# Optimization experiments

Measured on AMD Instinct MI355X. Metric: run time of the kernel, lower is better.

## Reference

```python
"""One inference step (DEPTH layers) of a hybrid streaming encoder trunk.

Each layer is a single pre-RMSNorm mixer sub-layer with two parallel token-mixer
branches (Griffin-style gated merge), then a Gemma-3n style per-layer input
embedding add. A final RMSNorm closes the trunk.

  u = RMSNorm(x)
  [xl | gl | xp | gp | ml | mp] = u @ W_in   (one combined input projection)
  branch A (RG-LRU, width D_LRU=D_MODEL): causal depthwise conv (width 4) on xl ->
      RG-LRU recurrence -> * SiLU(gl)
  branch B (multi-scale pooling, width D_POOL in 4 groups): trailing causal mean over
      2/4/8/16 frames minus the frame itself -> per-group linear map 128->256 (D_MODEL
      wide) -> per-channel scale -> * SiLU(gp)
  merged = sigmoid(ml) * A + sigmoid(mp) * B ;  x = x + merged @ W_out
  x = x + sigmoid(RMSNorm(x) @ W_pg) * (p[i] @ W_pe)

Inputs:
  x_prompt   (BATCH, SEQ, D_MODEL)          first SEQ frames of new streams (positions 0..SEQ-1)
  x_sample   (DEC_BATCH, DEC_SEQ, D_MODEL)  next frames of running streams (positions PAST_LEN..)
  p_prompt   (DEPTH, BATCH, SEQ, D_PLE)     per-layer input embeddings, prompt group
  p_sample   (DEPTH, DEC_BATCH, DEC_SEQ, D_PLE)
  state_conv (DEPTH, DEC_BATCH, CONV_W-1, D_LRU)   last 3 pre-conv rows of the RG-LRU branch
  state_lru  (DEPTH, DEC_BATCH, D_LRU)             RG-LRU hidden state
  state_pool (DEPTH, DEC_BATCH, POOL_STATE, D_POOL) last 15 pooling-input rows
  + weights (leading DEPTH axis except final_norm)

Returns the tuple
  (y_prompt          (BATCH, SEQ, D_MODEL),
   y_sample          (DEC_BATCH, DEC_SEQ, D_MODEL),
   new_conv_prompt   (DEPTH, BATCH, CONV_W-1, D_LRU),
   new_lru_prompt    (DEPTH, BATCH, D_LRU),
   new_pool_prompt   (DEPTH, BATCH, POOL_STATE, D_POOL),
   new_conv_sample   (DEPTH, DEC_BATCH, CONV_W-1, D_LRU),
   new_lru_sample    (DEPTH, DEC_BATCH, D_LRU),
   new_pool_sample   (DEPTH, DEC_BATCH, POOL_STATE, D_POOL))
"""
import jax, jax.numpy as jnp
from jax import lax

D_MODEL = 1024
BATCH = 16
SEQ = 2048
DEPTH = 1
DEC_BATCH = 32
DEC_SEQ = 32
PAST_LEN = 2048

D_LRU = D_MODEL
N_LRU_HEADS = 16
LRU_BLOCK = D_LRU // N_LRU_HEADS
LRU_C = 8.0
CONV_W = 4
POOL_WINDOWS = (2, 4, 8, 16)
N_POOL_GROUPS = len(POOL_WINDOWS)
D_POOL = D_MODEL // 2
POOL_GROUP = D_POOL // N_POOL_GROUPS
POOL_OUT_GROUP = D_MODEL // N_POOL_GROUPS
POOL_STATE = max(POOL_WINDOWS) - 1
D_PLE = 256
EPS = 1e-6
SPLITS = (D_LRU, 2 * D_LRU, 2 * D_LRU + D_POOL, 2 * D_LRU + D_POOL + D_MODEL,
          2 * D_LRU + D_POOL + 2 * D_MODEL)
IN_COLS = 2 * D_LRU + D_POOL + 3 * D_MODEL


def rmsnorm(x, g):
    xf = x.astype(jnp.float32)
    y = xf * lax.rsqrt(jnp.mean(xf * xf, axis=-1, keepdims=True) + EPS)
    return (y * g.astype(jnp.float32)).astype(x.dtype)


def causal_conv(x, state, w, b):
    T = x.shape[1]
    z = jnp.concatenate([state.astype(x.dtype), x], axis=1)
    y = sum(z[:, k:k + T] * w[k] for k in range(CONV_W)) + b
    return y, z[:, -(CONV_W - 1):]


def rg_lru(x, h0, pos0, w_a, b_a, w_i, b_i, lam):
    B, T, _ = x.shape
    xb = x.reshape(B, T, N_LRU_HEADS, LRU_BLOCK)
    r = jax.nn.sigmoid(jnp.einsum('bthi,hij->bthj', xb, w_a).reshape(B, T, D_LRU) + b_a)
    i = jax.nn.sigmoid(jnp.einsum('bthi,hij->bthj', xb, w_i).reshape(B, T, D_LRU) + b_i)
    log_a = -LRU_C * r.astype(jnp.float32) * jax.nn.softplus(-lam.astype(jnp.float32))
    a = jnp.exp(log_a)
    mult = jnp.sqrt(-jnp.expm1(2.0 * log_a))
    pos = (pos0 + jnp.arange(T))[None, :, None]
    mult = jnp.where(pos == 0, 1.0, mult)
    bterm = mult * (i.astype(jnp.float32) * x.astype(jnp.float32))
    bterm = bterm.at[:, 0].add(a[:, 0] * h0.astype(jnp.float32))

    def combine(left, right):
        a1, b1 = left
        a2, b2 = right
        return a1 * a2, a2 * b1 + b2

    _, h = lax.associative_scan(combine, (a, bterm), axis=1)
    return h.astype(x.dtype), h[:, -1].astype(h0.dtype)


def multi_pool(x, state, pos0):
    B, T, _ = x.shape
    z_raw = jnp.concatenate([state.astype(x.dtype), x], axis=1)
    z = z_raw.astype(jnp.float32)
    c = jnp.concatenate([jnp.zeros((B, 1, D_POOL), jnp.float32), jnp.cumsum(z, axis=1)], axis=1)
    pos = pos0 + jnp.arange(T)
    outs = []
    for g, w in enumerate(POOL_WINDOWS):
        sl = slice(g * POOL_GROUP, (g + 1) * POOL_GROUP)
        end = c[:, POOL_STATE + 1:POOL_STATE + 1 + T, sl]
        start = c[:, POOL_STATE + 1 - w:POOL_STATE + 1 - w + T, sl]
        cnt = jnp.minimum(w, pos + 1).astype(jnp.float32)[None, :, None]
        outs.append((end - start) / cnt - z[:, POOL_STATE:, sl])
    pooled = jnp.concatenate(outs, axis=-1).astype(x.dtype)
    return pooled, z_raw[:, -POOL_STATE:].astype(state.dtype)


def mixer_layer(x, p, conv_s, lru_s, pool_s, pos0, norm_mix, w_in, conv_w, conv_b,
                w_rg_a, b_rg_a, w_rg_i, b_rg_i, lru_lambda, w_pool, b_pool, pool_scale,
                w_out, norm_ple, w_ple_gate, w_ple):
    B, T, _ = x.shape
    u = rmsnorm(x, norm_mix)
    proj = u @ w_in
    xl, gl, xp, gp, ml, mp = jnp.split(proj, SPLITS, axis=-1)
    xc, new_conv = causal_conv(xl, conv_s, conv_w, conv_b)
    h, new_lru = rg_lru(xc, lru_s, pos0, w_rg_a, b_rg_a, w_rg_i, b_rg_i, lru_lambda)
    lru_out = h * jax.nn.silu(gl)
    pooled, new_pool = multi_pool(xp, pool_s, pos0)
    pg = jnp.einsum('btgi,gij->btgj', pooled.reshape(B, T, N_POOL_GROUPS, POOL_GROUP), w_pool) + b_pool
    pool_out = pg.reshape(B, T, D_MODEL) * pool_scale * jax.nn.silu(gp)
    merged = jax.nn.sigmoid(ml) * lru_out + jax.nn.sigmoid(mp) * pool_out
    x = x + merged @ w_out
    gate = jax.nn.sigmoid(rmsnorm(x, norm_ple) @ w_ple_gate)
    x = x + gate * (p @ w_ple)
    return x, new_conv, new_lru, new_pool


def setup_inputs(seed: int = 0) -> dict:
    key = jax.random.key(seed)
    ks = jax.random.split(key, 32)
    f32 = jnp.float32
    nrm = lambda k, shape, s: jax.random.normal(k, shape, f32) * s
    a0 = jax.random.uniform(ks[13], (DEPTH, D_LRU), f32, 0.9, 0.999)
    s = a0 ** (1.0 / LRU_C)
    lru_lambda = jnp.log(s) - jnp.log1p(-s)
    return {
        "x_prompt": nrm(ks[0], (BATCH, SEQ, D_MODEL), 1.0),
        "x_sample": nrm(ks[1], (DEC_BATCH, DEC_SEQ, D_MODEL), 1.0),
        "p_prompt": nrm(ks[2], (DEPTH, BATCH, SEQ, D_PLE), 1.0),
        "p_sample": nrm(ks[3], (DEPTH, DEC_BATCH, DEC_SEQ, D_PLE), 1.0),
        "state_conv": nrm(ks[4], (DEPTH, DEC_BATCH, CONV_W - 1, D_LRU), 1.0),
        "state_lru": nrm(ks[5], (DEPTH, DEC_BATCH, D_LRU), 0.5),
        "state_pool": nrm(ks[6], (DEPTH, DEC_BATCH, POOL_STATE, D_POOL), 1.0),
        "norm_mix": 1.0 + nrm(ks[7], (DEPTH, D_MODEL), 0.05),
        "w_in": nrm(ks[8], (DEPTH, D_MODEL, IN_COLS), D_MODEL ** -0.5),
        "conv_w": nrm(ks[9], (DEPTH, CONV_W, D_LRU), CONV_W ** -0.5),
        "conv_b": nrm(ks[10], (DEPTH, D_LRU), 0.02),
        "w_rg_a": nrm(ks[11], (DEPTH, N_LRU_HEADS, LRU_BLOCK, LRU_BLOCK), LRU_BLOCK ** -0.5),
        "b_rg_a": nrm(ks[12], (DEPTH, D_LRU), 0.02),
        "w_rg_i": nrm(ks[14], (DEPTH, N_LRU_HEADS, LRU_BLOCK, LRU_BLOCK), LRU_BLOCK ** -0.5),
        "b_rg_i": nrm(ks[15], (DEPTH, D_LRU), 0.02),
        "lru_lambda": lru_lambda,
        "w_pool": nrm(ks[16], (DEPTH, N_POOL_GROUPS, POOL_GROUP, POOL_OUT_GROUP), POOL_GROUP ** -0.5),
        "b_pool": nrm(ks[17], (DEPTH, N_POOL_GROUPS, POOL_OUT_GROUP), 0.02),
        "pool_scale": 1.0 + nrm(ks[18], (DEPTH, D_MODEL), 0.1),
        "w_out": nrm(ks[19], (DEPTH, D_MODEL, D_MODEL), D_MODEL ** -0.5),
        "norm_ple": 1.0 + nrm(ks[20], (DEPTH, D_MODEL), 0.05),
        "w_ple_gate": nrm(ks[21], (DEPTH, D_MODEL, D_MODEL), D_MODEL ** -0.5),
        "w_ple": nrm(ks[22], (DEPTH, D_PLE, D_MODEL), D_PLE ** -0.5),
        "final_norm": 1.0 + nrm(ks[23], (D_MODEL,), 0.05),
    }


def reference(x_prompt, x_sample, p_prompt, p_sample, state_conv, state_lru, state_pool,
              norm_mix, w_in, conv_w, conv_b, w_rg_a, b_rg_a, w_rg_i, b_rg_i, lru_lambda,
              w_pool, b_pool, pool_scale, w_out, norm_ple, w_ple_gate, w_ple, final_norm):
    dt = x_prompt.dtype
    bp = x_prompt.shape[0]
    hp, hs = x_prompt, x_sample
    conv_p_l, lru_p_l, pool_p_l = [], [], []
    conv_s_l, lru_s_l, pool_s_l = [], [], []
    for i in range(DEPTH):
        wts = (norm_mix[i], w_in[i], conv_w[i], conv_b[i], w_rg_a[i], b_rg_a[i], w_rg_i[i],
               b_rg_i[i], lru_lambda[i], w_pool[i], b_pool[i], pool_scale[i], w_out[i],
               norm_ple[i], w_ple_gate[i], w_ple[i])
        hp, cp, lp, pp = mixer_layer(
            hp, p_prompt[i],
            jnp.zeros((bp, CONV_W - 1, D_LRU), dt),
            jnp.zeros((bp, D_LRU), state_lru.dtype),
            jnp.zeros((bp, POOL_STATE, D_POOL), dt),
            0, *wts)
        hs, cs, ls, ps = mixer_layer(
            hs, p_sample[i], state_conv[i], state_lru[i], state_pool[i],
            PAST_LEN, *wts)
        conv_p_l.append(cp); lru_p_l.append(lp); pool_p_l.append(pp)
        conv_s_l.append(cs); lru_s_l.append(ls); pool_s_l.append(ps)
    y_prompt = rmsnorm(hp, final_norm)
    y_sample = rmsnorm(hs, final_norm)
    return (y_prompt, y_sample,
            jnp.stack(conv_p_l, 0), jnp.stack(lru_p_l, 0), jnp.stack(pool_p_l, 0),
            jnp.stack(conv_s_l, 0), jnp.stack(lru_s_l, 0), jnp.stack(pool_s_l, 0))
```

## Files before the change

kernel.hip:

```cpp
#include <hip/hip_runtime.h>
#include <hip/hip_cooperative_groups.h>
#include <cstdio>
#include <cstdint>
namespace cg = cooperative_groups;

#define LAS __attribute__((address_space(3)))
typedef unsigned short bf16_t;
typedef short bf16x8 __attribute__((ext_vector_type(8)));
typedef float f32x4 __attribute__((ext_vector_type(4)));
typedef float f32x2 __attribute__((ext_vector_type(2)));
typedef unsigned u32x4 __attribute__((ext_vector_type(4)));
typedef unsigned u32x2 __attribute__((ext_vector_type(2)));

constexpr int D = 1024, SEQ = 2048, NB = 16, DB = 32, DS = 32;
constexpr int NP = NB * SEQ;
constexpr int NS = DB * DS;
constexpr int M = NP + NS;
constexpr int INC = 5632, DPLE = 256, DPOOL = 512;
constexpr int C_XL = 0, C_GL = 1024, C_XP = 2048, C_GP = 2560, C_ML = 3584, C_MP = 4608;
constexpr int PC = 3584, P_XL = 0, P_XP = 1024, P_FL = 1536, P_FP = 2560;
constexpr float EPS = 1e-6f;
constexpr int PAST = 2048;

constexpr size_t MiB = 1u << 20;
constexpr size_t WS_CTL = 0, CTL_ZERO_BYTES = 32 * 1024;
constexpr size_t WS_WIN = 1 * MiB;
constexpr size_t WS_WOUT = 12 * MiB;
constexpr size_t WS_WPG = 14 * MiB;
constexpr size_t WS_WPE = 16 * MiB;
constexpr size_t WS_WRA = 16 * MiB + 512 * 1024;
constexpr size_t WS_WRI = WS_WRA + 128 * 1024;
constexpr size_t WS_WPOOL = WS_WRI + 128 * 1024;
constexpr size_t WS_PB = 17 * MiB;
constexpr size_t WS_U = 34 * MiB;
constexpr size_t WS_MERGED = 340 * MiB;
constexpr size_t WS_C7 = 104 * MiB;
constexpr size_t WS_RS = 103 * MiB;
constexpr size_t WS_SS2 = 100 * MiB;
constexpr size_t WS_SS3 = 103 * MiB;
constexpr size_t WS_PROJ = 106 * MiB;
constexpr size_t WS_X2B = WS_PROJ;
constexpr size_t WS_PE = WS_PROJ + 66 * MiB;
constexpr size_t WS_GPRE = WS_PROJ + 132 * MiB;
constexpr size_t WS_END = 469 * MiB;
static_assert(WS_PROJ + (size_t)M * PC * 2 <= WS_END, "ws map");

constexpr size_t O_Y = 0;
constexpr size_t O_CONV_P = (size_t)M * D;
constexpr size_t O_LRU_P = O_CONV_P + (size_t)NB * 3 * D;
constexpr size_t O_POOL_P = O_LRU_P + (size_t)NB * D;
constexpr size_t O_CONV_S = O_POOL_P + (size_t)NB * 15 * DPOOL;
constexpr size_t O_LRU_S = O_CONV_S + (size_t)DB * 3 * D;
constexpr size_t O_POOL_S = O_LRU_S + (size_t)DB * D;
constexpr size_t O_END = O_POOL_S + (size_t)DB * 15 * DPOOL;

#ifndef REP_P0
#define REP_P0 1
#endif
#ifndef REP_P1
#define REP_P1 1
#endif
#ifndef REP_P2
#define REP_P2 1
#endif
#ifndef REP_P3
#define REP_P3 1
#endif
constexpr int NWAVES = 8;
constexpr int LDS_BYTES = 147456;

namespace pg8 {
constexpr int BM = 256, BK = 64, HALF = 128, HTB = HALF * BK * 2, STAGE_BYTES = 8 * HTB, NXCD = 8, WGM = 8;
__host__ __device__ __forceinline__ int lds_byte(int r, int c) { const int st = (r >> 4) * 2 + (c >> 5), rr = r & 15, cc = c & 31, ob = rr * 64 + cc * 2; return st * 1024 + (ob ^ (((ob >> 9) & 1) << 5)); }
__host__ __device__ __forceinline__ void stage_rc(int b, int& R, int& C) { const int st = b / 1024, sb = b % 1024, swz = sb ^ (((sb >> 9) & 1) << 5); R = (st >> 1) * 16 + swz / 64; C = (st & 1) * 32 + (swz % 64) / 2; }
__host__ __device__ __forceinline__ int perm32(int rho) { const int n = rho >> 4, i = rho & 15; return 8 * (i >> 2) + 4 * n + (i & 3); }

struct Unit { int pm, pn, hoff, half; };
struct Gemm { const bf16_t* A; const bf16_t* Bt; int M, N, K; };

struct StaticOrder {
    int nM, nN, nwg, G, c;
    __host__ __device__ void init(int M_, int N_, int G_, int c_) { nM = M_ / BM; nN = N_ / BM; nwg = nM * nN; G = G_; c = c_; }
    __host__ __device__ bool next(int i, Unit& u) const {
        const long L = (long)i * G + c; if (L >= nwg) return false;
        int wgid = (int)L; { const int q = nwg / NXCD, r = nwg % NXCD, xcd = wgid % NXCD, off = wgid / NXCD; wgid = (xcd < r ? xcd * (q + 1) : r * (q + 1) + (xcd - r) * q) + off; }
        const int nig = WGM * nN, gid = wgid / nig, fm = gid * WGM, gsz = (nM - fm) < WGM ? (nM - fm) : WGM;
        u.pm = fm + ((wgid % nig) % gsz); u.pn = (wgid % nig) / gsz; u.hoff = 0; u.half = 0; return true;
    }
    __device__ __forceinline__ void a_ready(const Unit&) const {}
    __device__ __forceinline__ void done(const Unit&) const {}
};

typedef __bf16 bf16x2_n __attribute__((ext_vector_type(2)));
__device__ __forceinline__ unsigned cvt_pk_bf16(float lo, float hi) { const f32x2 v = {lo, hi}; return __builtin_bit_cast(unsigned, __builtin_convertvector(v, bf16x2_n)); }

struct EpiBf16 {
    static constexpr bool PERM = true, AFTER_DRAIN = false;
    bf16_t* O; int ldc;
    template <bool HM> __device__ __forceinline__ void init(f32x4 (&acc)[2][2][4][2], const Unit&, int, int, int, int) const {
#pragma unroll
        for (int a = 0; a < 2; ++a)
#pragma unroll
            for (int b = 0; b < 2; ++b)
#pragma unroll
                for (int m = 0; m < 4; ++m)
#pragma unroll
                    for (int n = 0; n < 2; ++n) acc[a][b][m][n] = (f32x4){0.f, 0.f, 0.f, 0.f};
    }
    template <bool HM> __device__ __forceinline__ void store(const f32x4 (&acc)[2][2][4][2], const Unit& u, int wr, int wc, int fr, int fq) const {
        const int row0 = u.pm * BM + u.hoff + wr * 64 + fr; const int col0 = u.pn * BM + wc * 32 + 8 * fq;
#pragma unroll
        for (int ai = 0; ai < 2; ++ai) if (!(HM && ai == 1 && u.half))
#pragma unroll
            for (int m = 0; m < 4; ++m) { bf16_t* rowp = O + (size_t)(row0 + ai * HALF + m * 16) * ldc + col0;
#pragma unroll
                for (int bj = 0; bj < 2; ++bj) { const f32x4 v0 = acc[ai][bj][m][0], v1 = acc[ai][bj][m][1];
                    u32x4 w; w.x = cvt_pk_bf16(v0[0], v0[1]); w.y = cvt_pk_bf16(v0[2], v0[3]); w.z = cvt_pk_bf16(v1[0], v1[1]); w.w = cvt_pk_bf16(v1[2], v1[3]);
                    *(u32x4*)(rowp + bj * HALF) = w; } }
    }
};
struct EpiProj {
    static constexpr bool PERM = true, AFTER_DRAIN = false;
    bf16_t* O;
    template <bool HM> __device__ __forceinline__ void init(f32x4 (&acc)[2][2][4][2], const Unit&, int, int, int, int) const {
#pragma unroll
        for (int a = 0; a < 2; ++a)
#pragma unroll
            for (int b = 0; b < 2; ++b)
#pragma unroll
                for (int m = 0; m < 4; ++m)
#pragma unroll
                    for (int n = 0; n < 2; ++n) acc[a][b][m][n] = (f32x4){0.f, 0.f, 0.f, 0.f};
    }
    static __device__ __forceinline__ unsigned gate2pk(float ga, float gb, float ma, float mb) {
        const f32x2 g = (f32x2){ga, gb}; const f32x2 t = g * -1.44269504088896341f;
        const f32x2 dg = (f32x2){__builtin_amdgcn_exp2f(t[0]), __builtin_amdgcn_exp2f(t[1])} + 1.0f, dm = (f32x2){__builtin_amdgcn_exp2f(ma), __builtin_amdgcn_exp2f(mb)} + 1.0f;
        const f32x2 den = dg * dm; const f32x2 f = g * (f32x2){__builtin_amdgcn_rcpf(den[0]), __builtin_amdgcn_rcpf(den[1])};
        return cvt_pk_bf16(f[0], f[1]);
    }
    template <bool HM> __device__ __forceinline__ void store(const f32x4 (&acc)[2][2][4][2], const Unit& u, int wr, int wc, int fr, int fq) const {
        const int row0 = u.pm * BM + u.hoff + wr * 64 + fr;
        if (u.pn < 4) {
            bf16_t* base = O + (size_t)M * P_XL + ((size_t)(4 * u.pn + (wc >> 1)) * M + row0) * 64 + 32 * (wc & 1) + 8 * fq;
#pragma unroll
            for (int ai = 0; ai < 2; ++ai) if (!(HM && ai == 1 && u.half))
#pragma unroll
                for (int m = 0; m < 4; ++m)
#pragma unroll
                    for (int bj = 0; bj < 2; ++bj) { const f32x4 v0 = acc[ai][bj][m][0], v1 = acc[ai][bj][m][1];
                        u32x4 w; w.x = cvt_pk_bf16(v0[0], v0[1]); w.y = cvt_pk_bf16(v0[2], v0[3]); w.z = cvt_pk_bf16(v1[0], v1[1]); w.w = cvt_pk_bf16(v1[2], v1[3]);
                        __builtin_nontemporal_store(w, (u32x4*)(base + ((size_t)(2 * bj) * M + ai * HALF + m * 16) * 64)); }
        } else if (u.pn < 6) {
            bf16_t* base = O + (size_t)M * P_XP + ((size_t)(2 * (u.pn - 4)) * M + row0) * 128 + 32 * wc + 8 * fq;
#pragma unroll
            for (int ai = 0; ai < 2; ++ai) if (!(HM && ai == 1 && u.half))
#pragma unroll
                for (int m = 0; m < 4; ++m)
#pragma unroll
                    for (int bj = 0; bj < 2; ++bj) { const f32x4 v0 = acc[ai][bj][m][0], v1 = acc[ai][bj][m][1];
                        u32x4 w; w.x = cvt_pk_bf16(v0[0], v0[1]); w.y = cvt_pk_bf16(v0[2], v0[3]); w.z = cvt_pk_bf16(v1[0], v1[1]); w.w = cvt_pk_bf16(v1[2], v1[3]);
                        __builtin_nontemporal_store(w, (u32x4*)(base + ((size_t)bj * M + ai * HALF + m * 16) * 128)); }
        } else {
            const int q = u.pn - 6;
            bf16_t* base = O + (size_t)M * (P_FL + (q >> 3) * 1024) + ((size_t)(2 * (q & 7) + (wc >> 1)) * M + row0) * 64 + 32 * (wc & 1) + 8 * fq;
#pragma unroll
            for (int ai = 0; ai < 2; ++ai) if (!(HM && ai == 1 && u.half))
#pragma unroll
                for (int m = 0; m < 4; ++m) {
                    const f32x4 g0 = acc[ai][0][m][0], g1 = acc[ai][0][m][1], m0 = acc[ai][1][m][0], m1 = acc[ai][1][m][1];
                    u32x4 w; w.x = gate2pk(g0[0], g0[1], m0[0], m0[1]); w.y = gate2pk(g0[2], g0[3], m0[2], m0[3]);
                    w.z = gate2pk(g1[0], g1[1], m1[0], m1[1]); w.w = gate2pk(g1[2], g1[3], m1[2], m1[3]);
                    __builtin_nontemporal_store(w, (u32x4*)(base + (size_t)(ai * HALF + m * 16) * 64)); }
        }
    }
};
struct EpiRes1 {
    static constexpr bool PERM = true, AFTER_DRAIN = false;
    const bf16_t* U; const float* rs; bf16_t* x2b; float* ss;
    template <bool HM> __device__ __forceinline__ void init(f32x4 (&acc)[2][2][4][2], const Unit& u, int wr, int wc, int fr, int fq) const {
        const bf16_t* ub = U + (size_t)(u.pm * BM + u.hoff) * D + u.pn * BM;
        const unsigned loff = (unsigned)((wr * 64 + fr) * D + wc * 32 + 8 * fq);
        const float* rsb = rs + u.pm * BM + u.hoff + wr * 64 + fr;
        if (HM && u.half) {
#pragma unroll
            for (int b = 0; b < 2; ++b)
#pragma unroll
                for (int m = 0; m < 4; ++m)
#pragma unroll
                    for (int n = 0; n < 2; ++n) acc[1][b][m][n] = (f32x4){0.f, 0.f, 0.f, 0.f};
        }
#pragma unroll
        for (int ai = 0; ai < 2; ++ai) if (!(HM && ai == 1 && u.half))
#pragma unroll
            for (int m = 0; m < 4; ++m) { const bf16_t* rb = ub + (ai * HALF + m * 16) * D; const float r = rsb[ai * HALF + m * 16];
#pragma unroll
                for (int bj = 0; bj < 2; ++bj) { const u32x4 w = __builtin_nontemporal_load((const u32x4*)(rb + loff + bj * HALF));
                    acc[ai][bj][m][0] = (f32x4){__uint_as_float(w.x << 16) * r, __uint_as_float(w.x & 0xffff0000u) * r, __uint_as_float(w.y << 16) * r, __uint_as_float(w.y & 0xffff0000u) * r};
                    acc[ai][bj][m][1] = (f32x4){__uint_as_float(w.z << 16) * r, __uint_as_float(w.z & 0xffff0000u) * r, __uint_as_float(w.w << 16) * r, __uint_as_float(w.w & 0xffff0000u) * r}; } }
    }
    template <bool HM> __device__ __forceinline__ void store(const f32x4 (&acc)[2][2][4][2], const Unit& u, int wr, int wc, int fr, int fq) const {
        const int row0 = u.pm * BM + u.hoff + wr * 64 + fr, col0 = u.pn * BM + wc * 32 + 8 * fq;
#pragma unroll
        for (int ai = 0; ai < 2; ++ai) if (!(HM && ai == 1 && u.half))
#pragma unroll
            for (int m = 0; m < 4; ++m) { const int row = row0 + ai * HALF + m * 16; const size_t off = (size_t)row * D + col0; float s = 0.f;
#pragma unroll
                for (int bj = 0; bj < 2; ++bj) { const f32x4 v0 = acc[ai][bj][m][0], v1 = acc[ai][bj][m][1];
                    s += ((v0[0] * v0[0] + v0[1] * v0[1]) + (v0[2] * v0[2] + v0[3] * v0[3])) + ((v1[0] * v1[0] + v1[1] * v1[1]) + (v1[2] * v1[2] + v1[3] * v1[3]));
                    u32x4 w; w.x = cvt_pk_bf16(v0[0], v0[1]); w.y = cvt_pk_bf16(v0[2], v0[3]); w.z = cvt_pk_bf16(v1[0], v1[1]); w.w = cvt_pk_bf16(v1[2], v1[3]);
                    *(u32x4*)(x2b + off + bj * HALF) = w; }
                s += __shfl_xor(s, 16); s += __shfl_xor(s, 32);
                if (fq == 0) ss[(size_t)row * 16 + u.pn * 4 + wc] = s; }
    }
};
struct PanelOrder {
    int c;
    __device__ __forceinline__ bool next(int i, Unit& u) const {
        if (i < 2) { const int xcd = c & 7, slot = c >> 3; u.pm = 64 * i + 8 * xcd + (slot & 7); u.pn = slot >> 3; u.hoff = 0; u.half = 0; return true; }
        return false;
    }
    __device__ __forceinline__ void a_ready(const Unit&) const {}
    __device__ __forceinline__ void done(const Unit&) const {}
};
struct TailOrder {
    int nN, c, count;
    __device__ __forceinline__ bool next(int i, Unit& u) const {
        if (i == 0 && c < count) { const int fu = c >> 1; u.pm = 128 + fu / nN; u.pn = fu % nN; u.hoff = (c & 1) * HALF; u.half = 1; return true; }
        return false;
    }
    __device__ __forceinline__ void a_ready(const Unit&) const {}
    __device__ __forceinline__ void done(const Unit&) const {}
};
struct PanelTail {
    int c;
    __device__ __forceinline__ bool next(int i, Unit& u) const {
        if (i < 2) { const int xcd = c & 7, slot = c >> 3; u.pm = 64 * i + 8 * xcd + (slot & 7); u.pn = slot >> 3; u.hoff = 0; u.half = 0; return true; }
        if (i == 2 && c < 32) { const int fu = c >> 1; u.pm = 128 + (fu >> 2); u.pn = fu & 3; u.hoff = (c & 1) * HALF; u.half = 1; return true; }
        return false;
    }
    __device__ __forceinline__ void a_ready(const Unit&) const {}
    __device__ __forceinline__ void done(const Unit&) const {}
};
struct PeA {
    int c;
    __device__ __forceinline__ bool next(int i, Unit& u) const {
        if (i == 0 && c >= 32) { const int cc = c - 32, xcd = cc & 7, slot = cc >> 3; u.pm = 8 * xcd + (slot & 7); u.pn = slot >> 3; u.hoff = 0; u.half = 0; return true; }
        return false;
    }
    __device__ __forceinline__ void a_ready(const Unit&) const {}
    __device__ __forceinline__ void done(const Unit&) const {}
};
struct PeB {
    int c;
    static __device__ __forceinline__ void unit_of(int id, Unit& u) { const int i = id >> 8, cc = id & 255, xcd = cc & 7, slot = cc >> 3; u.pm = 64 * i + 8 * xcd + (slot & 7); u.pn = slot >> 3; u.hoff = 0; u.half = 0; }
    __device__ __forceinline__ bool next(int i, Unit& u) const {
        if (c < 32) return false;
        if (i == 0) { unit_of(224 + (c - 32), u); return true; }
        if (i == 1 && c < 96) { unit_of(448 + (c - 32), u); return true; }
        if (i == 1 && c >= 96 && c < 128) { const int t = c - 96, fu = t >> 1; u.pm = 128 + (fu >> 2); u.pn = fu & 3; u.hoff = (t & 1) * HALF; u.half = 1; return true; }
        return false;
    }
    __device__ __forceinline__ void a_ready(const Unit&) const {}
    __device__ __forceinline__ void done(const Unit&) const {}
};
template <class Epi, class Sched, bool ALIGN_EPI = false, bool SP2 = false, bool HALFM = false>
__device__ __forceinline__ void gemm_phase(LAS unsigned char* lds, const Gemm g, const Sched& S, const Epi& E, const int wave_s) {
    int tid; { int l; asm volatile("v_mbcnt_lo_u32_b32 %0, -1, 0\n\tv_mbcnt_hi_u32_b32 %0, -1, %0" : "=v"(l)); tid = wave_s * 64 + l; }
    const int wid = __builtin_amdgcn_readfirstlane(tid >> 6), lane = tid & 63, wr = wid >> 2, wc = wid & 3, fr = lane & 15, fq = lane >> 4;
    const int K = g.K, nt = K / BK;
    unsigned voffA[2], voffB[2];
#pragma unroll
    for (int i = 0; i < 2; ++i) { int R, C; stage_rc(tid * 16 + i * 8192, R, C); const int Rb = Epi::PERM ? ((R & ~31) + perm32(R & 31)) : R;
        voffA[i] = (unsigned)(R * K + C) * 2u; voffB[i] = (unsigned)(Rb * K + C) * 2u; }
    const size_t kstep = (size_t)(BK * 2);
    const size_t hstep = (size_t)HALF * K * 2;
    const size_t tstep = 2 * hstep;
    const unsigned ldsw = (unsigned)wid * 1024u;
    const int aoff = lds_byte(wr * 64 + fr, fq * 8), boff = lds_byte(wc * 32 + fr, fq * 8);
#define PG8_SA(b, h) (((b) * 2 + (h)) * HTB)
#define PG8_SB(b, h) ((4 + (b) * 2 + (h)) * HTB)
#define PG8_STAGE(bufoff, gbase, voff) do { _Pragma("unroll") for (int _i = 0; _i < 2; ++_i) \
        __builtin_amdgcn_global_load_lds((const unsigned*)((const char*)(gbase) + (voff)[_i]), (LAS unsigned*)(lds + (bufoff) + ldsw + _i * 8192), 16, 0, 0); } while (0)
#define PG8_LDA(dst, b, h) do { _Pragma("unroll") for (int m = 0; m < 4; ++m) _Pragma("unroll") for (int k = 0; k < 2; ++k) dst[m][k] = *(const LAS bf16x8*)(lds + PG8_SA(b, h) + aoff + m * 2048 + k * 1024); } while (0)
#define PG8_LDB(dst, b, h) do { _Pragma("unroll") for (int n = 0; n < 2; ++n) _Pragma("unroll") for (int k = 0; k < 2; ++k) dst[n][k] = *(const LAS bf16x8*)(lds + PG8_SB(b, h) + boff + n * 2048 + k * 1024); } while (0)
#define PG8_MMA(ai, bj, At, Bt) do { __builtin_amdgcn_s_setprio(1); _Pragma("unroll") for (int m = 0; m < 4; ++m) _Pragma("unroll") for (int n = 0; n < 2; ++n) _Pragma("unroll") for (int k = 0; k < 2; ++k) \
        acc[ai][bj][m][n] = __builtin_amdgcn_mfma_f32_16x16x32_bf16(Bt[n][k], At[m][k], acc[ai][bj][m][n], 0, 0, 0); __builtin_amdgcn_s_setprio(0); } while (0)
#define PG8_WAIT_V(n) asm volatile("s_waitcnt vmcnt(" #n ")" ::: "memory")
#define PG8_WAIT_L(n) asm volatile("s_waitcnt lgkmcnt(" #n ")" ::: "memory")
#define PG8_BAR __builtin_amdgcn_s_barrier()
#define PG8_SCHED __builtin_amdgcn_sched_barrier(0)
    static_assert(!HALFM || SP2, "half-M units are implemented for the SP2 loop only");
    Unit cur{0, 0, 0, 0}, nxt{0, 0, 0, 0}; int ui = 0;
    if (!S.next(0, cur)) return;
    f32x4 acc[2][2][4][2];
    E.template init<HALFM>(acc, cur, wr, wc, fr, fq);
    bf16x8 At[4][2], B0[2][2], B1[2][2];
    bool chalf = HALFM && cur.half != 0; size_t cahs = chalf ? 0 : hstep;
    const char* cA = (const char*)g.A + (size_t)cur.pm * tstep + (HALFM ? (size_t)cur.hoff * K * 2 : 0); const char* cB = (const char*)g.Bt + (size_t)cur.pn * tstep;
    S.a_ready(cur);
    if constexpr (SP2) {
        PG8_STAGE(PG8_SB(0, 0), cB, voffB); PG8_STAGE(PG8_SB(0, 1), cB + hstep, voffB); PG8_STAGE(PG8_SA(0, 0), cA, voffA); PG8_STAGE(PG8_SA(0, 1), cA + cahs, voffA);
        if (wr == 1) PG8_BAR;
        PG8_WAIT_V(2); PG8_BAR;
        PG8_STAGE(PG8_SB(1, 0), cB + kstep, voffB); PG8_STAGE(PG8_SA(1, 0), cA + kstep, voffA); PG8_STAGE(PG8_SB(1, 1), cB + hstep + kstep, voffB);
        PG8_WAIT_V(6); PG8_BAR;
    } else {
        PG8_STAGE(PG8_SB(0, 0), cB, voffB); PG8_STAGE(PG8_SA(0, 0), cA, voffA); PG8_STAGE(PG8_SB(0, 1), cB + hstep, voffB); PG8_STAGE(PG8_SA(0, 1), cA + cahs, voffA);
        if (wr == 1) PG8_BAR;
        PG8_WAIT_V(4); PG8_BAR;
        PG8_STAGE(PG8_SB(1, 0), cB + kstep, voffB); PG8_STAGE(PG8_SA(1, 0), cA + kstep, voffA); PG8_STAGE(PG8_SB(1, 1), cB + hstep + kstep, voffB);
        PG8_WAIT_V(6); PG8_BAR;
    }
    for (;;) {
        const bool has_next = S.next(ui + 1, nxt);
        const bool nhalf = HALFM && has_next && nxt.half != 0; const size_t nahs = has_next ? (nhalf ? 0 : hstep) : cahs;
        const char* nA = has_next ? (const char*)g.A + (size_t)nxt.pm * tstep + (HALFM ? (size_t)nxt.hoff * K * 2 : 0) : cA; const char* nB = has_next ? (const char*)g.Bt + (size_t)nxt.pn * tstep : cB;
        for (int t = 0; t < nt; t += 2) {
            const bool last = (t == nt - 2);
            const char* a1 = cA + (size_t)(t + 1) * kstep;
            const char* a2 = last ? nA : cA + (size_t)(t + 2) * kstep; const char* b2 = last ? nB : cB + (size_t)(t + 2) * kstep;
            const char* a3 = a2 + kstep; const char* b3 = b2 + kstep; const size_t ahs2 = last ? nahs : cahs;
            if (last && has_next) S.a_ready(nxt);
            if constexpr (SP2) {
            PG8_LDB(B0, 0, 0); PG8_LDB(B1, 0, 1); PG8_SCHED; PG8_LDA(At, 0, 0); PG8_STAGE(PG8_SA(1, 1), a1 + cahs, voffA);
            PG8_WAIT_V(8); PG8_WAIT_L(0); PG8_BAR; PG8_MMA(0, 0, At, B0); PG8_MMA(0, 1, At, B1); PG8_BAR; PG8_SCHED;
            if (!chalf) PG8_LDA(At, 0, 1); PG8_STAGE(PG8_SB(0, 0), b2, voffB); PG8_STAGE(PG8_SB(0, 1), b2 + hstep, voffB); PG8_STAGE(PG8_SA(0, 0), a2, voffA);
            PG8_WAIT_V(8); PG8_WAIT_L(0); PG8_BAR; if (!chalf) { PG8_MMA(1, 0, At, B0); PG8_MMA(1, 1, At, B1); } PG8_BAR; PG8_SCHED;
            PG8_LDB(B0, 1, 0); PG8_LDB(B1, 1, 1); PG8_SCHED; PG8_LDA(At, 1, 0); PG8_STAGE(PG8_SA(0, 1), a2 + ahs2, voffA);
            PG8_WAIT_V(8); PG8_WAIT_L(0); PG8_BAR; PG8_MMA(0, 0, At, B0); PG8_MMA(0, 1, At, B1); PG8_BAR; PG8_SCHED;
            if (!chalf) PG8_LDA(At, 1, 1); PG8_STAGE(PG8_SB(1, 0), b3, voffB); PG8_STAGE(PG8_SB(1, 1), b3 + hstep, voffB); PG8_STAGE(PG8_SA(1, 0), a3, voffA);
            PG8_WAIT_V(8); PG8_WAIT_L(0); PG8_BAR; if (!chalf) { PG8_MMA(1, 0, At, B0); PG8_MMA(1, 1, At, B1); } PG8_BAR; PG8_SCHED;
            } else {
            PG8_LDB(B0, 0, 0); PG8_SCHED; PG8_LDA(At, 0, 0); PG8_STAGE(PG8_SA(1, 1), a1 + cahs, voffA);
            PG8_WAIT_L(8); PG8_BAR; PG8_WAIT_L(0); PG8_MMA(0, 0, At, B0); PG8_BAR; PG8_SCHED;
            PG8_LDB(B1, 0, 1); PG8_STAGE(PG8_SB(0, 0), b2, voffB);
            PG8_BAR; PG8_WAIT_L(0); PG8_MMA(0, 1, At, B1); PG8_BAR;
            PG8_LDA(At, 0, 1); PG8_STAGE(PG8_SA(0, 0), a2, voffA);
            PG8_BAR; PG8_WAIT_L(0); PG8_MMA(1, 0, At, B0); PG8_BAR; PG8_SCHED;
            PG8_STAGE(PG8_SB(0, 1), b2 + hstep, voffB);
            PG8_WAIT_V(6); PG8_BAR; PG8_MMA(1, 1, At, B1); PG8_BAR;
            PG8_LDB(B0, 1, 0); PG8_SCHED; PG8_LDA(At, 1, 0); PG8_STAGE(PG8_SA(0, 1), a2 + ahs2, voffA);
            PG8_WAIT_L(8); PG8_BAR; PG8_WAIT_L(0); PG8_MMA(0, 0, At, B0); PG8_BAR; PG8_SCHED;
            PG8_LDB(B1, 1, 1); PG8_STAGE(PG8_SB(1, 0), b3, voffB);
            PG8_BAR; PG8_WAIT_L(0); PG8_MMA(0, 1, At, B1); PG8_BAR;
            PG8_LDA(At, 1, 1); PG8_STAGE(PG8_SA(1, 0), a3, voffA);
            PG8_BAR; PG8_WAIT_L(0); PG8_MMA(1, 0, At, B0); PG8_BAR; PG8_SCHED;
            PG8_STAGE(PG8_SB(1, 1), b3 + hstep, voffB);
            PG8_WAIT_V(6); PG8_BAR; PG8_MMA(1, 1, At, B1); PG8_BAR;
            }
        }
        if constexpr (ALIGN_EPI) { if (wr == 0) PG8_BAR; }
        E.template store<HALFM>(acc, cur, wr, wc, fr, fq); S.done(cur);
        if (!has_next) break;
        E.template init<HALFM>(acc, nxt, wr, wc, fr, fq);
        cur = nxt; cA = nA; cB = nB; ++ui; chalf = nhalf; cahs = nahs;
        if constexpr (ALIGN_EPI) { if (wr == 1) PG8_BAR; }
    }
    PG8_WAIT_V(0);
    if constexpr (!ALIGN_EPI) { if (wr == 0) PG8_BAR; }
    PG8_BAR;
#undef PG8_SA
#undef PG8_SB
#undef PG8_STAGE
#undef PG8_LDA
#undef PG8_LDB
#undef PG8_MMA
#undef PG8_WAIT_V
#undef PG8_WAIT_L
#undef PG8_BAR
#undef PG8_SCHED
}
}

__device__ __forceinline__ int lane_id_asm() { int l; asm volatile("v_mbcnt_lo_u32_b32 %0, -1, 0\n\tv_mbcnt_hi_u32_b32 %0, -1, %0" : "=v"(l)); return l; }
__device__ __forceinline__ int opaque_tid(int wave_s) { return wave_s * 64 + lane_id_asm(); }
#define LDS_WAIT() asm volatile("s_waitcnt lgkmcnt(0)" ::: "memory")
__device__ __forceinline__ unsigned f2bf(float f) { unsigned u = __float_as_uint(f); return (u + 0x7fffu + ((u >> 16) & 1u)) >> 16; }
__device__ __forceinline__ unsigned pk2(float lo, float hi) { return pg8::cvt_pk_bf16(lo, hi); }
__device__ __forceinline__ float bf2f(bf16_t v) { return __uint_as_float(((unsigned)v) << 16); }
__device__ __forceinline__ float dpp_add(float v, const int ctrl_is) {
    return v;
}
template <int CTRL> __device__ __forceinline__ float dpp_mov(float v) { return __int_as_float(__builtin_amdgcn_update_dpp(0, __float_as_int(v), CTRL, 0xf, 0xf, true)); }
__device__ __forceinline__ float wave_sum(float v) {
    v += dpp_mov<0xB1>(v);
    v += dpp_mov<0x4E>(v);
    v += dpp_mov<0x141>(v);
    v += dpp_mov<0x140>(v);
    v += __shfl_xor(v, 16); v += __shfl_xor(v, 32);
    return v;
}
__device__ __forceinline__ float fexp(float x) { return __builtin_amdgcn_exp2f(x * 1.44269504088896341f); }
__device__ __forceinline__ float sigm(float x) { return __builtin_amdgcn_rcpf(1.0f + fexp(-x)); }
typedef __bf16 bf16x2_t __attribute__((ext_vector_type(2)));
__device__ __forceinline__ unsigned cvt_pk_native(float lo, float hi) { const f32x2 v = {lo, hi}; return __builtin_bit_cast(unsigned, __builtin_convertvector(v, bf16x2_t)); }
__device__ __forceinline__ unsigned short f2bf_hw(float x) { return (unsigned short)pg8::cvt_pk_bf16(x, x); }
__device__ __forceinline__ float one_minus_exp(float x, float e) {
    const float p = -x * (1.0f + x * (0.5f + x * (1.0f / 6.0f + x * (1.0f / 24.0f + x * (1.0f / 120.0f + x * (1.0f / 720.0f))))));
    const float q = 1.0f - e * e;
    return x > -0.25f ? p : q;
}

namespace mx {
constexpr int XS = 144;
constexpr int PS = 272;
constexpr int L_XLR = 0;
constexpr int L_XPR = L_XLR + 144 * XS;
constexpr int L_FL = L_XPR + 144 * PS;
constexpr int L_FP = L_FL + 64 * XS;
constexpr int L_AX = L_FP + 64 * XS;
constexpr int L_AP = L_AX + 2 * 64 * XS;
constexpr int L_OUT = L_AP + 2 * 64 * PS;
constexpr int L_COMP = L_OUT + 64 * XS;
constexpr int L_CARRY = L_COMP + 512;
constexpr int L_END = L_CARRY + 512;
static_assert(L_END <= LDS_BYTES - 256, "mixer LDS map");

#define MX_BAR() do { asm volatile("s_waitcnt lgkmcnt(0)" ::: "memory"); __builtin_amdgcn_s_barrier(); asm volatile("" ::: "memory"); } while (0)

__device__ __forceinline__ float ldbf(const LAS unsigned char* p) { return __uint_as_float(((unsigned)*(const LAS unsigned short*)p) << 16); }
typedef short v4s __attribute__((ext_vector_type(4)));

struct MixP {
    const bf16_t* proj; bf16_t* merged; float* out;
    const float* state_conv; const float* state_lru; const float* state_pool;
    const float* conv_w; const float* conv_b; const float* b_rg_a; const float* b_rg_i; const float* lru_lambda; const float* b_pool; const float* pool_scale;
    const bf16_t* wt_ra; const bf16_t* wt_ri; const bf16_t* wt_pool;
};
struct MixC {
    bf16x8 wfa[2], wfi[2], wfp[4];
    float cw0, cw1, cw2, cw3, cb, ba, bi, c7, bp;
    int hf, fq, fr, nmt, Tc, wave;
    const LAS unsigned char* pxl;
    LAS unsigned char* paxw;
    const LAS unsigned char* paxr;
    const LAS unsigned char* papr;
    const LAS unsigned char* pfl;
    LAS unsigned char* pout;
    bf16x8 bandA; int W;
    const LAS unsigned char* ptr;
    LAS unsigned char* papw;
    LAS unsigned char* pcomp; LAS unsigned char* pcarry;
};
struct MixS2 { float av[2][4], bv[2][4], fl[2][4], pl[2][4], PA[2], PB[2], TA[2], TB[2], AW, BW; };

template <int CB, int PAR>
__device__ __forceinline__ void mixer_s1(const MixC& C, const int posc, float (&xc)[2][4]) {
    const int hf = C.hf;
    unsigned short xr[2][7];
#pragma unroll
    for (int mi = 0; mi < 2; ++mi)
#pragma unroll
        for (int i = 0; i < 7; ++i) xr[mi][i] = *(const LAS unsigned short*)(C.pxl + (CB + 16 * mi + i - 3) * XS);
    v4s lo[4], hi[4];
#pragma unroll
    for (int nn = 0; nn < 4; ++nn) { lo[nn] = __builtin_amdgcn_ds_read_tr16_b64_v4i16((LAS v4s*)(C.ptr + (CB - 16) * PS + 32 * nn)); hi[nn] = __builtin_amdgcn_ds_read_tr16_b64_v4i16((LAS v4s*)(C.ptr + (CB - 12) * PS + 32 * nn)); }
    asm volatile("s_waitcnt lgkmcnt(0)" ::: "memory");
    bf16x8 bA = C.bandA;
    if (posc == 0 && (C.wave & 3) == 0) {
        const int cn = (C.fr + 1 < C.W) ? C.fr + 1 : C.W; const float rc = __builtin_amdgcn_rcpf((float)cn); short bw[8];
#pragma unroll
        for (int jj = 0; jj < 8; ++jj) { const int dd = C.fr + 16 - (8 * C.fq + jj); const float cf = ((dd >= 0 && dd < C.W) ? rc : 0.f) - (dd == 0 ? 1.0f : 0.f); bw[jj] = (short)f2bf_hw(cf); }
        bA = (bf16x8){bw[0], bw[1], bw[2], bw[3], bw[4], bw[5], bw[6], bw[7]};
    }
    f32x4 q[4];
#pragma unroll
    for (int nn = 0; nn < 4; ++nn) { const bf16x8 zf = (bf16x8){lo[nn][0], lo[nn][1], lo[nn][2], lo[nn][3], hi[nn][0], hi[nn][1], hi[nn][2], hi[nn][3]};
        q[nn] = __builtin_amdgcn_mfma_f32_16x16x32_bf16(bA, zf, (f32x4){0.f, 0.f, 0.f, 0.f}, 0, 0, 0); }
#pragma unroll
    for (int mi = 0; mi < 2; ++mi) if (2 * hf + mi < C.nmt) {
        float xv[7];
#pragma unroll
        for (int i = 0; i < 7; ++i) xv[i] = __uint_as_float(((unsigned)xr[mi][i]) << 16);
#pragma unroll
        for (int j = 0; j < 4; j += 2) {
            f32x2 a = (f32x2){xv[j], xv[j + 1]} * C.cw0 + C.cb;
            a = (f32x2){xv[j + 1], xv[j + 2]} * C.cw1 + a; a = (f32x2){xv[j + 2], xv[j + 3]} * C.cw2 + a; a = (f32x2){xv[j + 3], xv[j + 4]} * C.cw3 + a;
            xc[mi][j] = a[0]; xc[mi][j + 1] = a[1];
            const unsigned pk = pg8::cvt_pk_bf16(a[0], a[1]);
            *(LAS unsigned short*)(C.paxw + PAR * 64 * XS + (16 * mi + j) * XS) = (unsigned short)pk; *(LAS unsigned short*)(C.paxw + PAR * 64 * XS + (16 * mi + j + 1) * XS) = (unsigned short)(pk >> 16); }
    }
    if (16 * (C.wave & 3) < C.Tc) {
#pragma unroll
        for (int nn = 0; nn < 4; ++nn) {
            const unsigned p01 = pg8::cvt_pk_bf16(q[nn][0], q[nn][1]), p23 = pg8::cvt_pk_bf16(q[nn][2], q[nn][3]);
            LAS unsigned char* pw = C.papw + PAR * 64 * PS + 32 * nn;
            *(LAS unsigned short*)(pw) = (unsigned short)p01; *(LAS unsigned short*)(pw + PS) = (unsigned short)(p01 >> 16);
            *(LAS unsigned short*)(pw + 2 * PS) = (unsigned short)p23; *(LAS unsigned short*)(pw + 3 * PS) = (unsigned short)(p23 >> 16);
        }
    }
}

template <int PAR>
__device__ __forceinline__ void mixer_s2(const MixC& C, const int posc, const float (&xc)[2][4], MixS2& R) {
    const int hf = C.hf, fq = C.fq;
    bf16x8 afx[2][2], afp[2][4]; unsigned flr[2][4], fpr[2][4]; float LA[2], LB[2];
#pragma unroll
    for (int mi = 0; mi < 2; ++mi) {
#pragma unroll
        for (int ks = 0; ks < 2; ++ks) afx[mi][ks] = *(const LAS bf16x8*)(C.paxr + PAR * 64 * XS + 16 * mi * XS + 64 * ks);
#pragma unroll
        for (int ks = 0; ks < 4; ++ks) afp[mi][ks] = *(const LAS bf16x8*)(C.papr + PAR * 64 * PS + 16 * mi * PS + 64 * ks);
#pragma unroll
        for (int j = 0; j < 4; ++j) { flr[mi][j] = *(const LAS unsigned short*)(C.pfl + (16 * mi + j) * XS); fpr[mi][j] = *(const LAS unsigned short*)(C.pfl + (L_FP - L_FL) + (16 * mi + j) * XS); }
    }
    asm volatile("s_waitcnt lgkmcnt(0)" ::: "memory");
#pragma unroll
    for (int mi = 0; mi < 2; ++mi) {
        f32x4 accA = (f32x4){0.f, 0.f, 0.f, 0.f}, accB = accA, accP = accA;
#pragma unroll
        for (int ks = 0; ks < 2; ++ks) {
            accA = __builtin_amdgcn_mfma_f32_16x16x32_bf16(afx[mi][ks], C.wfa[ks], accA, 0, 0, 0);
            accB = __builtin_amdgcn_mfma_f32_16x16x32_bf16(afx[mi][ks], C.wfi[ks], accB, 0, 0, 0); }
#pragma unroll
        for (int ks = 0; ks < 4; ++ks) accP = __builtin_amdgcn_mfma_f32_16x16x32_bf16(afp[mi][ks], C.wfp[ks], accP, 0, 0, 0);
#pragma unroll
        for (int j = 0; j < 4; j += 2) {
            const f32x2 za = (f32x2){accA[j], accA[j + 1]} + C.ba, zi = (f32x2){accB[j], accB[j + 1]} + C.bi;
            const f32x2 da = (f32x2){__builtin_amdgcn_exp2f(za[0]), __builtin_amdgcn_exp2f(za[1])} + 1.0f, di = (f32x2){__builtin_amdgcn_exp2f(zi[0]), __builtin_amdgcn_exp2f(zi[1])} + 1.0f;
            const f32x2 r = (f32x2){__builtin_amdgcn_rcpf(da[0]), __builtin_amdgcn_rcpf(da[1])}, ig = (f32x2){__builtin_amdgcn_rcpf(di[0]), __builtin_amdgcn_rcpf(di[1])};
            const f32x2 la = r * C.c7;
            const f32x2 a = (f32x2){__builtin_amdgcn_exp2f(la[0]), __builtin_amdgcn_exp2f(la[1])};
            const f32x2 om = 1.0f - a * a;
            f32x2 mult = (f32x2){__builtin_amdgcn_sqrtf(om[0]), __builtin_amdgcn_sqrtf(om[1])};
            if (mi == 0 && j == 0) mult[0] = (posc == 0 && hf == 0 && fq == 0) ? 1.0f : mult[0];
            const f32x2 bq = mult * (ig * (f32x2){xc[mi][j], xc[mi][j + 1]});
            R.av[mi][j] = a[0]; R.av[mi][j + 1] = a[1]; R.bv[mi][j] = bq[0]; R.bv[mi][j + 1] = bq[1];
            R.fl[mi][j] = __uint_as_float(flr[mi][j] << 16); R.fl[mi][j + 1] = __uint_as_float(flr[mi][j + 1] << 16);
            const f32x2 pq = ((f32x2){accP[j], accP[j + 1]} + C.bp) * (f32x2){__uint_as_float(fpr[mi][j] << 16), __uint_as_float(fpr[mi][j + 1] << 16)};
            R.pl[mi][j] = pq[0]; R.pl[mi][j + 1] = pq[1];
        }
        const bool mv = 2 * hf + mi < C.nmt;
        LA[mi] = mv ? (R.av[mi][0] * R.av[mi][1]) * (R.av[mi][2] * R.av[mi][3]) : 1.0f;
        LB[mi] = mv ? ((R.bv[mi][0] * R.av[mi][1] + R.bv[mi][1]) * R.av[mi][2] + R.bv[mi][2]) * R.av[mi][3] + R.bv[mi][3] : 0.0f;
    }
    {
        const int fr = C.fr;
        float A0[2], A1[2], A2[2], A3[2], B0[2], B1[2], B2[2], B3[2];
#pragma unroll
        for (int mi = 0; mi < 2; ++mi) { A0[mi] = __shfl(LA[mi], fr); A1[mi] = __shfl(LA[mi], fr + 16); A2[mi] = __shfl(LA[mi], fr + 32); A3[mi] = __shfl(LA[mi], fr + 48);
            B0[mi] = __shfl(LB[mi], fr); B1[mi] = __shfl(LB[mi], fr + 16); B2[mi] = __shfl(LB[mi], fr + 32); B3[mi] = __shfl(LB[mi], fr + 48); }
#pragma unroll
        for (int mi = 0; mi < 2; ++mi) {
            const float p2a = A1[mi] * A0[mi], p2b = A1[mi] * B0[mi] + B1[mi], p3a = A2[mi] * p2a, p3b = A2[mi] * p2b + B2[mi];
            R.TA[mi] = A3[mi] * p3a; R.TB[mi] = A3[mi] * p3b + B3[mi];
            R.PA[mi] = fq == 0 ? 1.f : (fq == 1 ? A0[mi] : (fq == 2 ? p2a : p3a));
            R.PB[mi] = fq == 0 ? 0.f : (fq == 1 ? B0[mi] : (fq == 2 ? p2b : p3b));
        }
    }
    R.AW = R.TA[0] * R.TA[1]; R.BW = R.TB[0] * R.TA[1] + R.TB[1];
    if (hf == 0 && fq == 0) { *(LAS f32x2*)(C.pcomp) = (f32x2){R.AW, R.BW}; }
}

__device__ __forceinline__ void mixer_s3(const MixC& C, const int ck, const MixS2& R) {
    const int hf = C.hf, fq = C.fq;
    const float hprev = *(const LAS float*)(C.pcarry + (ck & 1) * 256);
    const f32x2 c0 = *(const LAS f32x2*)(C.pcomp);
    asm volatile("s_waitcnt lgkmcnt(0)" ::: "memory");
    const float hst = hf == 0 ? hprev : c0[0] * hprev + c0[1];
    if (hf == 1 && fq == 0) *(LAS float*)(C.pcarry + ((ck + 1) & 1) * 256) = R.AW * hst + R.BW;
#pragma unroll
    for (int mi = 0; mi < 2; ++mi) {
        const float hin = mi == 0 ? hst : R.TA[0] * hst + R.TB[0];
        const float h0 = R.av[mi][0] * (R.PA[mi] * hin + R.PB[mi]) + R.bv[mi][0], h1 = R.av[mi][1] * h0 + R.bv[mi][1], h2 = R.av[mi][2] * h1 + R.bv[mi][2], h3 = R.av[mi][3] * h2 + R.bv[mi][3];
        const f32x2 o01 = (f32x2){h0, h1} * (f32x2){R.fl[mi][0], R.fl[mi][1]} + (f32x2){R.pl[mi][0], R.pl[mi][1]}, o23 = (f32x2){h2, h3} * (f32x2){R.fl[mi][2], R.fl[mi][3]} + (f32x2){R.pl[mi][2], R.pl[mi][3]};
        const unsigned p01 = pg8::cvt_pk_bf16(o01[0], o01[1]), p23 = pg8::cvt_pk_bf16(o23[0], o23[1]);
        if (2 * hf + mi < C.nmt) {
            *(LAS unsigned short*)(C.pout + (16 * mi + 0) * XS) = (unsigned short)p01; *(LAS unsigned short*)(C.pout + (16 * mi + 1) * XS) = (unsigned short)(p01 >> 16);
            *(LAS unsigned short*)(C.pout + (16 * mi + 2) * XS) = (unsigned short)p23; *(LAS unsigned short*)(C.pout + (16 * mi + 3) * XS) = (unsigned short)(p23 >> 16); }
    }
}

__device__ __forceinline__ void mixer_item(LAS unsigned char* lds, const MixP& P, const int it, const int wave_s) {
    const int tid = opaque_tid(wave_s), lane = tid & 63, wave = __builtin_amdgcn_readfirstlane(tid >> 6), fr = lane & 15, fq = lane >> 4;
    const bool prm = it < 256;
    const int b = prm ? (it >> 4) : ((it - 256) >> 4), h = it & 15, g = h >> 2;
    const int T = prm ? SEQ : DS; const int grow0 = prm ? b * SEQ : NP + b * DS; const int pos0 = prm ? 0 : PAST;
    const int nck = (T + 63) >> 6; const int Tc = T < 64 ? T : 64; const int nmt = Tc >> 4;
    const int n = wave & 3, hf = wave >> 2;
    const int c16 = 16 * n + fr;
    const int d = h * 64 + c16;
    const int srow = tid >> 3, spc = tid & 7, xrow = tid >> 4, xpc = tid & 15;
    const int srow_c = srow < Tc ? srow : Tc - 1, xrow_c0 = xrow < Tc ? xrow : Tc - 1, xrow_c1 = (xrow + 32) < Tc ? (xrow + 32) : Tc - 1;
    MixC C;
    { const bf16_t* wa = P.wt_ra + h * 4096 + c16 * 64 + 8 * fq; const bf16_t* wi = P.wt_ri + h * 4096 + c16 * 64 + 8 * fq;
      C.wfa[0] = *(const bf16x8*)(wa); C.wfa[1] = *(const bf16x8*)(wa + 32); C.wfi[0] = *(const bf16x8*)(wi); C.wfi[1] = *(const bf16x8*)(wi + 32);
      const bf16_t* wp = P.wt_pool + g * 32768 + ((h & 3) * 64 + c16) * 128 + 8 * fq;
      C.wfp[0] = *(const bf16x8*)(wp); C.wfp[1] = *(const bf16x8*)(wp + 32); C.wfp[2] = *(const bf16x8*)(wp + 64); C.wfp[3] = *(const bf16x8*)(wp + 96); }
    C.cw0 = P.conv_w[0 * D + d]; C.cw1 = P.conv_w[1 * D + d]; C.cw2 = P.conv_w[2 * D + d]; C.cw3 = P.conv_w[3 * D + d]; C.cb = P.conv_b[d];
    C.ba = -1.44269504088896341f * P.b_rg_a[d]; C.bi = -1.44269504088896341f * P.b_rg_i[d];
    C.c7 = P.lru_lambda[d];
    C.bp = P.b_pool[g * 256 + (h & 3) * 64 + c16] * P.pool_scale[d];
    C.hf = hf; C.fq = fq; C.fr = fr; C.nmt = nmt; C.Tc = Tc; C.wave = wave;
    C.pxl = lds + L_XLR + (32 * hf + 4 * fq) * XS + c16 * 2;
    C.paxw = lds + L_AX + (32 * hf + 4 * fq) * XS + c16 * 2;
    C.paxr = lds + L_AX + (32 * hf + fr) * XS + 16 * fq;
    C.papr = lds + L_AP + (32 * hf + fr) * PS + 16 * fq;
    C.pfl = lds + L_FL + (32 * hf + 4 * fq) * XS + c16 * 2;
    C.pout = lds + L_OUT + (32 * hf + 4 * fq) * XS + c16 * 2;
    C.W = 2 << g;
    { short bw[8];
#pragma unroll
      for (int jj = 0; jj < 8; ++jj) { const int dd = fr + 16 - (8 * fq + jj); const float cf = ((dd >= 0 && dd < C.W) ? 1.0f / (float)C.W : 0.f) - (dd == 0 ? 1.0f : 0.f); bw[jj] = (short)f2bf(cf); }
      C.bandA = (bf16x8){bw[0], bw[1], bw[2], bw[3], bw[4], bw[5], bw[6], bw[7]}; }
    C.ptr = lds + L_XPR + (16 * (wave & 3) + 8 * fq + (fr >> 2)) * PS + (fr & 3) * 8 + (wave >> 2) * 128;
    C.papw = lds + L_AP + (16 * (wave & 3) + 4 * fq) * PS + ((wave >> 2) * 64 + fr) * 2;
    if (tid < 64) *(LAS unsigned*)(lds + L_XPR + tid * 4) = 0u;
    C.pcomp = lds + L_COMP + c16 * 8; C.pcarry = lds + L_CARRY + c16 * 4;
    if (hf == 0 && fq == 0) *(LAS float*)(C.pcarry) = prm ? 0.f : P.state_lru[(size_t)b * D + d];
    if (tid < 192) { const int r = tid >> 6, c = tid & 63; const float v = prm ? 0.f : P.state_conv[((size_t)b * 3 + r) * D + h * 64 + c];
        *(LAS unsigned short*)(lds + L_XLR + (13 + r) * XS + c * 2) = (unsigned short)f2bf(v); }
    for (int e = tid; e < 15 * 128; e += NWAVES * 64) { const int r = e >> 7, c = e & 127; const float v = prm ? 0.f : P.state_pool[((size_t)b * 15 + r) * DPOOL + g * 128 + c];
        *(LAS unsigned short*)(lds + L_XPR + (1 + r) * PS + c * 2) = (unsigned short)f2bf(v); }
    u32x4 hXL, hXP0, hXP1, sFL, sFP;
#define MX_LOADH(tc_) do { const int tc = (tc_) < T ? (tc_) : (nck - 1) * 64; \
        hXL = __builtin_nontemporal_load((const u32x4*)(P.proj + (size_t)M * P_XL + ((size_t)h * M + grow0 + tc + srow_c) * 64 + spc * 8)); \
        const bf16_t* px = P.proj + (size_t)M * P_XP + ((size_t)g * M + grow0 + tc) * 128 + xpc * 8; \
        hXP0 = *(const u32x4*)(px + (size_t)xrow_c0 * 128); hXP1 = *(const u32x4*)(px + (size_t)xrow_c1 * 128); } while (0)
#define MX_LOADF(tc_) do { const int tc = (tc_) < T ? (tc_) : (nck - 1) * 64; const bf16_t* pr = P.proj + ((size_t)h * M + grow0 + tc + srow_c) * 64 + spc * 8; \
        sFL = __builtin_nontemporal_load((const u32x4*)(pr + (size_t)M * P_FL)); sFP = __builtin_nontemporal_load((const u32x4*)(pr + (size_t)M * P_FP)); } while (0)
#define MX_WRITEH(NB) do { *(LAS u32x4*)(lds + L_XLR + ((NB) + srow) * XS + spc * 16) = hXL; \
        *(LAS u32x4*)(lds + L_XPR + ((NB) + xrow) * PS + xpc * 16) = hXP0; *(LAS u32x4*)(lds + L_XPR + ((NB) + xrow + 32) * PS + xpc * 16) = hXP1; \
        if ((NB) == 80) { if (srow >= 48) *(LAS u32x4*)(lds + L_XLR + (srow - 48) * XS + spc * 16) = hXL; \
                          if (xrow >= 16) *(LAS u32x4*)(lds + L_XPR + (xrow - 16) * PS + xpc * 16) = hXP1; } } while (0)
#define MX_WRITEF() do { *(LAS u32x4*)(lds + L_FL + srow * XS + spc * 16) = sFL; *(LAS u32x4*)(lds + L_FP + srow * XS + spc * 16) = sFP; } while (0)
#define MX_STORE(tc) do { if (srow < Tc) { const u32x4 o = *(const LAS u32x4*)(lds + L_OUT + srow * XS + spc * 16); \
        *(u32x4*)(P.merged + (size_t)(grow0 + (tc) + srow) * D + h * 64 + spc * 8) = o; } } while (0)
    MX_LOADH(0); MX_LOADF(0); MX_WRITEH(16); MX_WRITEF();
    MX_LOADH(64);
    MX_BAR();
    float xcA[2][4], xcB[2][4];
    mixer_s1<16, 0>(C, pos0, xcA);
    MX_BAR();
    MX_WRITEH(80);
    MX_BAR();
    MixS2 R;
    for (int ck = 0; ck < nck; ck += 2) {
        const int tch = ck * 64;
        MX_LOADH(tch + 128); MX_LOADF(tch + 64);
        mixer_s2<0>(C, pos0 + tch, xcA, R);
        if (ck + 1 < nck) mixer_s1<80, 1>(C, pos0 + tch + 64, xcB);
        MX_BAR();
        mixer_s3(C, ck, R);
        MX_WRITEH(16); MX_WRITEF();
        MX_BAR();
        MX_STORE(tch);
        if (ck + 1 < nck) {
            MX_LOADH(tch + 192); MX_LOADF(tch + 128);
            mixer_s2<1>(C, pos0 + tch + 64, xcB, R);
            if (ck + 2 < nck) mixer_s1<16, 0>(C, pos0 + tch + 128, xcA);
            MX_BAR();
            mixer_s3(C, ck + 1, R);
            MX_WRITEH(80); MX_WRITEF();
            MX_BAR();
            MX_STORE(tch + 64);
        }
    }
    {
        const int LB = ((nck - 1) & 1) ? 80 : 16;
        if (tid < 192) { const int r = tid >> 6, c = tid & 63;
            P.out[(prm ? O_CONV_P : O_CONV_S) + ((size_t)b * 3 + r) * D + h * 64 + c] = ldbf(lds + L_XLR + (LB + Tc - 3 + r) * XS + c * 2); }
        if ((h & 3) == 0) for (int e = tid; e < 15 * 128; e += NWAVES * 64) { const int r = e >> 7, c = e & 127;
            P.out[(prm ? O_POOL_P : O_POOL_S) + ((size_t)b * 15 + r) * DPOOL + g * 128 + c] = ldbf(lds + L_XPR + (LB + Tc - 15 + r) * PS + c * 2); }
        if (hf == 0 && fq == 0) P.out[(prm ? O_LRU_P : O_LRU_S) + (size_t)b * D + d] = *(const LAS float*)(C.pcarry + (nck & 1) * 256);
    }
    MX_BAR();
#undef MX_LOADH
#undef MX_LOADF
#undef MX_WRITEH
#undef MX_WRITEF
#undef MX_STORE
}
#undef MX_BAR
}

#define XB_TMO      128
#define XB_XCNT(j)  (256  + 64 * (j))
#define XB_XSUB(j)  (1280 + 64 * (j))
#define XB_XGEN(j)  (2304 + 64 * (j))
#define XB_TOP      3328
#define XB_TOPGEN   3392
#define XCD_BAR_WORDS 3456
#define XB_SPIN_CAP (1u << 18)
__device__ __forceinline__ unsigned xb_ld(unsigned* p)              { return __hip_atomic_load(p, __ATOMIC_RELAXED, __HIP_MEMORY_SCOPE_AGENT); }
__device__ __forceinline__ unsigned xb_add(unsigned* p, unsigned v) { return __hip_atomic_fetch_add(p, v, __ATOMIC_RELAXED, __HIP_MEMORY_SCOPE_AGENT); }
__device__ __forceinline__ unsigned xb_xcc_id() { return (unsigned)__builtin_amdgcn_s_getreg((3 << 11) | 20) & 0xFu; }
#define XB_SPIN(cond, bar) do { unsigned _sp = 0; while (cond) { __builtin_amdgcn_s_sleep(1); \
    if ((++_sp & 255u) == 0u) { if (xb_ld(&(bar)[XB_TMO])) break; if (_sp > XB_SPIN_CAP) { atomicAdd(&(bar)[XB_TMO], 1u); break; } } } } while (0)
struct XcdBarrier { unsigned* bar; unsigned x; volatile LAS unsigned* st; };
__device__ __forceinline__ XcdBarrier xcd_barrier_post(unsigned* bar, volatile LAS unsigned* st) {
    XcdBarrier b; b.bar = bar; b.x = xb_xcc_id(); b.st = st;
    if (threadIdx.x == 0) (void)xb_add(&bar[XB_XCNT(b.x)], 1u);
    return b;
}
__device__ __forceinline__ void xcd_barrier_complete(unsigned* bar, unsigned x, unsigned& nloc, unsigned& nx) {
    const unsigned G = gridDim.x * gridDim.y * gridDim.z;
    unsigned sum, cnt, mine, sp = 0u;
    for (;;) {
        sum = 0u; cnt = 0u; mine = 0u;
#pragma unroll
        for (unsigned j = 0; j < 16; ++j) { const unsigned c = xb_ld(&bar[XB_XCNT(j)]); sum += c; cnt += (c > 0u) ? 1u : 0u; mine = (j == x) ? c : mine; }
        if (sum == G) break;
        __builtin_amdgcn_s_sleep(1);
        if ((++sp & 255u) == 0u) { if (xb_ld(&bar[XB_TMO])) break; if (sp > XB_SPIN_CAP) { atomicAdd(&bar[XB_TMO], 1u); break; } }
    }
    nloc = mine > 0u ? mine : 1u; nx = cnt > 0u ? cnt : 1u;
}
__device__ __forceinline__ void xcd_barrier(const XcdBarrier& b, const int wave_s) {
    asm volatile("s_waitcnt vmcnt(0)" ::: "memory");
    __syncthreads();
    int bl_; asm volatile("v_mbcnt_lo_u32_b32 %0, -1, 0\n\tv_mbcnt_hi_u32_b32 %0, -1, %0" : "=v"(bl_));
    if (wave_s == 0 && bl_ == 0) {
        unsigned* bar = b.bar;
        __builtin_amdgcn_s_waitcnt(0);
        unsigned nloc = b.st[0], nx = b.st[1];
        if (nloc == 0u) { xcd_barrier_complete(bar, b.x, nloc, nx); b.st[0] = nloc; b.st[1] = nx; }
        const unsigned old = xb_add(&bar[XB_XSUB(b.x)], 1u);
        const unsigned gen = old / nloc;
        if (old + 1u == (gen + 1u) * nloc) {
            __builtin_amdgcn_fence(__ATOMIC_RELEASE, "agent");
            asm volatile("s_waitcnt vmcnt(0)" ::: "memory");
            const unsigned og = xb_add(&bar[XB_TOP], 1u);
            const unsigned tg = og / nx;
            if (og + 1u == (tg + 1u) * nx) xb_add(&bar[XB_TOPGEN], 1u);
            else XB_SPIN(xb_ld(&bar[XB_TOPGEN]) == tg, bar);
            __builtin_amdgcn_fence(__ATOMIC_ACQUIRE, "agent");
            xb_add(&bar[XB_XGEN(b.x)], 1u);
            asm volatile("s_waitcnt vmcnt(0)" ::: "memory");
        } else {
            XB_SPIN(xb_ld(&bar[XB_XGEN(b.x)]) == gen, bar);
            __builtin_amdgcn_fence(__ATOMIC_ACQUIRE, "agent");
            asm volatile("s_waitcnt vmcnt(0)" ::: "memory");
        }
    }
    __syncthreads();
}
constexpr int MISC_OFF = LDS_BYTES - 256;
constexpr int CW_BAR = 4096;

struct Args { const float* in[24]; float* out; unsigned char* ws; int ph_lo, ph_hi; };

__device__ __forceinline__ void p0_transpose_item(const float* W, int K, int N, bf16_t* WT, const float* kscale, LAS float* scr, int item, int lane, bool map_in = false, float cscale = 1.0f, const float* nscale = nullptr) {
    const int nblk = N / 32, kb = item / nblk, nb = item % nblk, k0 = 64 * kb, n0 = 32 * nb;
    int d0 = n0;
    if (map_in) {
        if (n0 < C_GL) d0 = P_XL + n0;
        else if (n0 < C_XP) { const int c = n0 - C_GL; d0 = P_FL + (c >> 7) * 256 + (c & 127); }
        else if (n0 < C_GP) d0 = P_XP + (n0 - C_XP);
        else if (n0 < C_ML) { const int c = n0 - C_GP; d0 = P_FL + 2048 + (c >> 7) * 256 + (c & 127); }
        else if (n0 < C_MP) { const int c = n0 - C_ML; d0 = P_FL + (c >> 7) * 256 + 128 + (c & 127); cscale = -1.44269504088896341f; }
        else { const int c = n0 - C_MP; d0 = P_FL + 2048 + (c >> 7) * 256 + 128 + (c & 127); cscale = -1.44269504088896341f; }
    }
    const float ns = (nscale ? nscale[n0 + (lane & 31)] : 1.0f) * cscale;
#pragma unroll 8
    for (int i = 0; i < 32; ++i) { const int kk = 2 * i + (lane >> 5); const float sc = (kscale ? kscale[k0 + kk] : 1.0f) * ns; scr[kk * 33 + (lane & 31)] = W[(size_t)(k0 + kk) * N + n0 + (lane & 31)] * sc; }
    LDS_WAIT(); asm volatile("" ::: "memory");
    const int c = lane & 7;
#pragma unroll
    for (int j = 0; j < 4; ++j) { const int n = (lane >> 3) + 8 * j; const LAS float* s = scr + (8 * c) * 33 + n;
        u32x4 o; o.x = pk2(s[0 * 33], s[1 * 33]); o.y = pk2(s[2 * 33], s[3 * 33]); o.z = pk2(s[4 * 33], s[5 * 33]); o.w = pk2(s[6 * 33], s[7 * 33]);
        *(u32x4*)(WT + (size_t)(d0 + n) * K + k0 + 8 * c) = o; }
    LDS_WAIT(); asm volatile("" ::: "memory");
}

__global__ void __launch_bounds__(NWAVES * 64, 2) fwd(Args args) {
    extern __shared__ __attribute__((aligned(16))) unsigned char lds_raw[];
    LAS unsigned char* lds = (LAS unsigned char*)lds_raw;
    const int G = gridDim.x, bid = blockIdx.x;
    const int NGW = G * NWAVES;
    unsigned char* ws = args.ws;
    const float* x_prompt = args.in[0]; const float* x_sample = args.in[1]; const float* p_prompt = args.in[2]; const float* p_sample = args.in[3];
    const float* state_conv = args.in[4]; const float* state_lru = args.in[5]; const float* state_pool = args.in[6];
    const float* norm_mix = args.in[7]; const float* w_in = args.in[8]; const float* conv_w = args.in[9]; const float* conv_b = args.in[10];
    const float* w_rg_a = args.in[11]; const float* b_rg_a = args.in[12]; const float* w_rg_i = args.in[13]; const float* b_rg_i = args.in[14];
    const float* lru_lambda = args.in[15]; const float* w_pool = args.in[16]; const float* b_pool = args.in[17]; const float* pool_scale = args.in[18];
    const float* w_out = args.in[19]; const float* norm_ple = args.in[20]; const float* w_ple_gate = args.in[21]; const float* w_ple = args.in[22]; const float* final_norm = args.in[23];
    float* out = args.out;
    bf16_t* Wt_in = (bf16_t*)(ws + WS_WIN); bf16_t* Wt_out = (bf16_t*)(ws + WS_WOUT); bf16_t* Wt_pg = (bf16_t*)(ws + WS_WPG); bf16_t* Wt_pe = (bf16_t*)(ws + WS_WPE);
    bf16_t* PB = (bf16_t*)(ws + WS_PB); bf16_t* U = (bf16_t*)(ws + WS_U); bf16_t* MERGED = (bf16_t*)(ws + WS_MERGED);
    float* SS2 = (float*)(ws + WS_SS2); float* RS = (float*)(ws + WS_RS);
    bf16_t* PROJ = (bf16_t*)(ws + WS_PROJ); bf16_t* X2B = (bf16_t*)(ws + WS_X2B); bf16_t* PE = (bf16_t*)(ws + WS_PE); bf16_t* GPRE = (bf16_t*)(ws + WS_GPRE);
    const int lo = args.ph_lo, hi = args.ph_hi;
    const int wave_s = __builtin_amdgcn_readfirstlane(threadIdx.x >> 6);
    if (threadIdx.x < 64) ((LAS unsigned*)(lds + MISC_OFF))[threadIdx.x] = 0u;
    __syncthreads();
    const XcdBarrier xbar = xcd_barrier_post((unsigned*)(ws + WS_CTL) + CW_BAR, (volatile LAS unsigned*)(lds + MISC_OFF) + 8);
#define IN(k) (lo <= (k) && (k) < hi)
#define BOTH(k) (IN(k) && IN((k) + 1))
#define GRID_BAR() do { xcd_barrier(xbar, wave_s); } while (0)

    if (IN(0)) {
      const int tid = opaque_tid(wave_s), lane = tid & 63, wave = wave_s, gw = bid * NWAVES + wave;
      for (int rep = 0; rep < REP_P0; ++rep) {
        LAS float* scr = (LAS float*)(lds + wave * 16384);
        constexpr int I_IN = (D / 64) * (INC / 32), I_SQ = (D / 64) * (D / 32), I_PE = (DPLE / 64) * (D / 32);
        constexpr int I_RG = 16 * 2, I_PL = 4 * 16;
        constexpr int NITEMS = I_IN + 2 * I_SQ + I_PE + 2 * I_RG + I_PL;
        for (int it = gw; it < NITEMS; it += NGW) {
            int r = it;
            if (r >= I_IN + 2 * I_SQ + I_PE) { r -= I_IN + 2 * I_SQ + I_PE;
                if (r < I_RG) { p0_transpose_item(w_rg_a + (r >> 1) * 4096, 64, 64, (bf16_t*)(ws + WS_WRA) + (r >> 1) * 4096, nullptr, scr, r & 1, lane, false, -1.44269504088896341f); continue; } r -= I_RG;
                if (r < I_RG) { p0_transpose_item(w_rg_i + (r >> 1) * 4096, 64, 64, (bf16_t*)(ws + WS_WRI) + (r >> 1) * 4096, nullptr, scr, r & 1, lane, false, -1.44269504088896341f); continue; } r -= I_RG;
                p0_transpose_item(w_pool + (r >> 4) * 32768, 128, 256, (bf16_t*)(ws + WS_WPOOL) + (r >> 4) * 32768, nullptr, scr, r & 15, lane, false, 1.0f, pool_scale + (r >> 4) * 256); continue; }
            if (r < I_IN) { p0_transpose_item(w_in, D, INC, Wt_in, norm_mix, scr, r, lane, true); continue; } r -= I_IN;
            if (r < I_SQ) { p0_transpose_item(w_out, D, D, Wt_out, nullptr, scr, r, lane); continue; } r -= I_SQ;
            if (r < I_SQ) { p0_transpose_item(w_ple_gate, D, D, Wt_pg, norm_ple, scr, r, lane); continue; } r -= I_SQ;
            p0_transpose_item(w_ple, DPLE, D, Wt_pe, nullptr, scr, r, lane);
        }
        if (gw < 16) { const int d = gw * 64 + lane; const float nl = -lru_lambda[d]; ((float*)(ws + WS_C7))[d] = -8.0f * 1.44269504088896341f * (fmaxf(nl, 0.f) + log1pf(expf(-fabsf(nl)))); }
        for (int m = gw; m < M; m += NGW) {
            const float* xrow = (m < NP) ? x_prompt + (size_t)m * D : x_sample + (size_t)(m - NP) * D;
            const f32x4* xr = (const f32x4*)xrow + lane;
            f32x4 v[4]; float s = 0.f;
#pragma unroll
            for (int j = 0; j < 4; ++j) { v[j] = __builtin_nontemporal_load(xr + 64 * j); s += (v[j][0] * v[j][0] + v[j][1] * v[j][1]) + (v[j][2] * v[j][2] + v[j][3] * v[j][3]); }
            const float ms = wave_sum(s) * (1.0f / D) + EPS; const float rstd = __builtin_amdgcn_rsqf(ms);
            if (lane == 0) RS[m] = ms * rstd;
            u32x2* o8 = (u32x2*)(U + (size_t)m * D) + lane;
#pragma unroll
            for (int j = 0; j < 4; ++j) { u32x2 w; w.x = pk2(v[j][0] * rstd, v[j][1] * rstd); w.y = pk2(v[j][2] * rstd, v[j][3] * rstd); o8[64 * j] = w; }
        }
        {
            const size_t nvec = (size_t)M * DPLE / 8, npv = (size_t)NP * DPLE / 8;
            for (size_t i = (size_t)bid * (NWAVES * 64) + tid; i < nvec; i += (size_t)G * NWAVES * 64) {
                const f32x4* src = (i < npv) ? (const f32x4*)p_prompt + 2 * i : (const f32x4*)p_sample + 2 * (i - npv);
                const f32x4 a = __builtin_nontemporal_load(src), b = __builtin_nontemporal_load(src + 1);
                u32x4 w; w.x = pk2(a[0], a[1]); w.y = pk2(a[2], a[3]); w.z = pk2(b[0], b[1]); w.w = pk2(b[2], b[3]);
                ((u32x4*)PB)[i] = w;
            }
        }
      }
        if (BOTH(0)) GRID_BAR();
    }

    if (IN(1)) {
        pg8::Gemm g{U, Wt_in, M, INC, D}; pg8::StaticOrder S; S.init(M, INC, G, bid);
        pg8::EpiProj E{PROJ};
        for (int rep = 0; rep < REP_P1; ++rep) pg8::gemm_phase<pg8::EpiProj, pg8::StaticOrder, true, true>(lds, g, S, E, wave_s);
        if (BOTH(1)) GRID_BAR();
    }

    if (IN(2)) {
        mx::MixP P{PROJ, MERGED, out, state_conv, state_lru, state_pool, conv_w, conv_b, b_rg_a, b_rg_i, (const float*)(ws + WS_C7), b_pool, pool_scale,
                   (const bf16_t*)(ws + WS_WRA), (const bf16_t*)(ws + WS_WRI), (const bf16_t*)(ws + WS_WPOOL)};
#ifndef SAMPLE_REP
#define SAMPLE_REP 1
#endif
        for (int ii = 0; ii < 1 + 2 * SAMPLE_REP; ++ii) mx::mixer_item(lds, P, ii == 0 ? bid : 256 + 2 * bid + ((ii - 1) & 1), wave_s);
        if (BOTH(2)) GRID_BAR();
    }

    if (IN(3)) {
        { pg8::Gemm g{MERGED, Wt_out, M, D, D}; pg8::PanelTail S{bid};
          pg8::EpiRes1 E{U, RS, X2B, SS2};
          pg8::gemm_phase<pg8::EpiRes1, pg8::PanelTail, true, true, true>(lds, g, S, E, wave_s); }
        { pg8::Gemm g{PB, Wt_pe, M, D, DPLE}; pg8::PeA S{bid};
          pg8::EpiBf16 E{PE, D};
          pg8::gemm_phase<pg8::EpiBf16, pg8::PeA, true, true, true>(lds, g, S, E, wave_s); }
        if (BOTH(3)) GRID_BAR();
    }

    if (IN(4)) {
        pg8::Gemm g{X2B, Wt_pg, M, D, D}; pg8::PanelTail S{bid};
        pg8::EpiBf16 E{GPRE, D};
        pg8::gemm_phase<pg8::EpiBf16, pg8::PanelTail, true, true, true>(lds, g, S, E, wave_s);
        { pg8::Gemm g2{PB, Wt_pe, M, D, DPLE}; pg8::PeB S2{bid};
          pg8::EpiBf16 E2{PE, D};
          pg8::gemm_phase<pg8::EpiBf16, pg8::PeB, true, true, true>(lds, g2, S2, E2, wave_s); }
        if (BOTH(4)) GRID_BAR();
    }

    if (IN(5)) {
        const int tid = opaque_tid(wave_s), lane = tid & 63, wave = wave_s, gw = bid * NWAVES + wave;
        f32x4 gsc[4];
#pragma unroll
        for (int j = 0; j < 2; ++j) { gsc[2 * j] = *(const f32x4*)(final_norm + 512 * j + 8 * lane); gsc[2 * j + 1] = *(const f32x4*)(final_norm + 512 * j + 8 * lane + 4); }
        u32x4 xq[2], gq[2], pq[2]; float pv;
#define P5_LOAD(m_) do { const size_t ro = (size_t)(m_) * D + 8 * lane; \
            xq[0] = __builtin_nontemporal_load((const u32x4*)(X2B + ro)); xq[1] = __builtin_nontemporal_load((const u32x4*)(X2B + ro + 512)); gq[0] = __builtin_nontemporal_load((const u32x4*)(GPRE + ro)); gq[1] = __builtin_nontemporal_load((const u32x4*)(GPRE + ro + 512)); \
            pq[0] = __builtin_nontemporal_load((const u32x4*)(PE + ro)); pq[1] = __builtin_nontemporal_load((const u32x4*)(PE + ro + 512)); pv = SS2[(size_t)(m_) * 16 + (lane & 15)]; } while (0)
        int m = gw;
        if (m < M) P5_LOAD(m);
        while (m < M) {
            u32x4 cx[2], cg[2], cp[2]; cx[0] = xq[0]; cx[1] = xq[1]; cg[0] = gq[0]; cg[1] = gq[1]; cp[0] = pq[0]; cp[1] = pq[1]; const float cpv = pv;
            const int mn = m + NGW;
            if (mn < M) P5_LOAD(mn);
            float t16 = cpv; t16 += dpp_mov<0xB1>(t16); t16 += dpp_mov<0x4E>(t16); t16 += dpp_mov<0x141>(t16); t16 += dpp_mov<0x140>(t16);
            const float rstd2 = __builtin_amdgcn_rsqf(t16 * (1.0f / D) + EPS);
            float v[16]; float s = 0.f;
#pragma unroll
            for (int j = 0; j < 2; ++j)
#pragma unroll
                for (int q = 0; q < 4; ++q) {
                    const unsigned xw = cx[j][q], gw2 = cg[j][q], pw = cp[j][q];
                    const float x0 = __uint_as_float(xw << 16), x1 = __uint_as_float(xw & 0xffff0000u);
                    const float g0 = __uint_as_float(gw2 << 16) * rstd2, g1 = __uint_as_float(gw2 & 0xffff0000u) * rstd2;
                    const float p0 = __uint_as_float(pw << 16), p1 = __uint_as_float(pw & 0xffff0000u);
                    const float y0 = x0 + p0 * sigm(g0), y1 = x1 + p1 * sigm(g1);
                    v[8 * j + 2 * q] = y0; v[8 * j + 2 * q + 1] = y1; s += y0 * y0 + y1 * y1;
                }
            const float rstd3 = __builtin_amdgcn_rsqf(wave_sum(s) * (1.0f / D) + EPS);
            float* yr = out + O_Y + (size_t)m * D + 8 * lane;
#pragma unroll
            for (int j = 0; j < 2; ++j) {
                f32x4 o0, o1;
#pragma unroll
                for (int q = 0; q < 4; ++q) { o0[q] = v[8 * j + q] * rstd3 * gsc[2 * j][q]; o1[q] = v[8 * j + 4 + q] * rstd3 * gsc[2 * j + 1][q]; }
                __builtin_nontemporal_store(o0, (f32x4*)(yr + 512 * j)); __builtin_nontemporal_store(o1, (f32x4*)(yr + 512 * j + 4));
            }
            m = mn;
        }
#undef P5_LOAD
    }
#undef IN
#undef BOTH
#undef GRID_BAR
}

extern "C" void kernel_launch(void* const* d_in, const int* in_sizes, int n_in, void* d_out, int out_size, void* d_ws, size_t ws_size, hipStream_t stream) {
    static int grid = 0;
    if (grid == 0) {
        if (n_in != 24 || (size_t)out_size != O_END || ws_size < WS_END) { fprintf(stderr, "kernel_launch: unexpected shapes: n_in %d out %d ws %zu\n", n_in, out_size, ws_size); grid = -1; return; }
        if (hipFuncSetAttribute((const void*)fwd, hipFuncAttributeMaxDynamicSharedMemorySize, LDS_BYTES) != hipSuccess) { fprintf(stderr, "kernel_launch: hipFuncSetAttribute failed\n"); grid = -1; return; }
        int dev = 0, cus = 0, per_cu = 0;
        (void)hipGetDevice(&dev); (void)hipDeviceGetAttribute(&cus, hipDeviceAttributeMultiprocessorCount, dev);
        (void)hipOccupancyMaxActiveBlocksPerMultiprocessor(&per_cu, (const void*)fwd, NWAVES * 64, LDS_BYTES);
        (void)hipGetLastError();
        if (cus != 256 || per_cu < 1) { fprintf(stderr, "kernel_launch: built for 256 CUs x 1 block; got %d CUs, %d blocks/CU\n", cus, per_cu); grid = -1; return; }
        grid = 256;
    }
    if (grid < 0) return;
    Args a{};
    for (int i = 0; i < 24; ++i) a.in[i] = (const float*)d_in[i];
    a.out = (float*)d_out; a.ws = (unsigned char*)d_ws;
#ifndef PHASE_SEQ
#define PHASE_SEQ {{0, 6}}
#endif
    static const int seq[][2] = PHASE_SEQ;
    hipError_t e = hipSuccess;
    for (unsigned li = 0; li < sizeof(seq) / sizeof(seq[0]); ++li) {
        if (hipMemsetAsync((char*)d_ws + WS_CTL, 0, CTL_ZERO_BYTES, stream) != hipSuccess) { fprintf(stderr, "kernel_launch: hipMemsetAsync failed\n"); return; }
        a.ph_lo = seq[li][0]; a.ph_hi = seq[li][1];
        hipLaunchKernelGGL(fwd, dim3(grid), dim3(NWAVES * 64), LDS_BYTES, stream, a);
        e = hipPeekAtLastError(); if (e != hipSuccess) break;
    }
    if (e != hipSuccess) fprintf(stderr, "kernel_launch: launch failed: %s\n", hipGetErrorString(e));
}
```

Measured before the change: 748.4 us.

## Serialize mixer chunk pipeline, add pooled-rows helper, and restructure XCD barrier

The mixer loop drops its two-stage software pipeline, where stage 1 of the next chunk overlapped stage 2 of the current one in double-buffered LDS. It now runs each chunk's stages in sequence with barriers between them, single-buffers the AX/AP LDS regions, and folds all projection loads into one prefetch per chunk. The cross-XCD barrier becomes leader-based: a fixed leader per XCD waits on the local counter, then everyone spins on a monotonic top counter, replacing the generation-counter handoff. It also adds REP_S* repetition macros that look like timing probes, an unused pooled_rows helper, and native bf16 pack conversions. Losing the overlap likely exposes latency, while the barrier change may cut atomic round trips.

```diff
diff --git a/kernel.hip b/kernel.hip
--- a/kernel.hip
+++ b/kernel.hip
@@ -409,8 +409,8 @@
 constexpr int L_FL = L_XPR + 144 * PS;
 constexpr int L_FP = L_FL + 64 * XS;
 constexpr int L_AX = L_FP + 64 * XS;
-constexpr int L_AP = L_AX + 2 * 64 * XS;
-constexpr int L_OUT = L_AP + 2 * 64 * PS;
+constexpr int L_AP = L_AX + 64 * XS;
+constexpr int L_OUT = L_AP + 64 * PS;
 constexpr int L_COMP = L_OUT + 64 * XS;
 constexpr int L_CARRY = L_COMP + 512;
 constexpr int L_END = L_CARRY + 512;
@@ -418,8 +418,30 @@
 
 #define MX_BAR() do { asm volatile("s_waitcnt lgkmcnt(0)" ::: "memory"); __builtin_amdgcn_s_barrier(); asm volatile("" ::: "memory"); } while (0)
 
+__device__ __forceinline__ float lo16(unsigned v) { return __uint_as_float(v << 16); }
+__device__ __forceinline__ float hi16(unsigned v) { return __uint_as_float(v & 0xffff0000u); }
 __device__ __forceinline__ float ldbf(const LAS unsigned char* p) { return __uint_as_float(((unsigned)*(const LAS unsigned short*)p) << 16); }
-typedef short v4s __attribute__((ext_vector_type(4)));
+
+template <int W, int CB>
+__device__ __forceinline__ void pooled_rows(const LAS unsigned char* pxr, LAS unsigned char* pap, int pos_w0) {
+    unsigned v[W + 7];
+#pragma unroll
+    for (int k = 0; k < W + 7; ++k) v[k] = *(const LAS unsigned*)(pxr + (CB - (W - 1) + k) * PS);
+    f32x2 sv = (f32x2){0.f, 0.f};
+#pragma unroll
+    for (int k = 0; k < W - 1; ++k) sv += (f32x2){lo16(v[k]), hi16(v[k])};
+    const bool early = pos_w0 + 1 < W;
+#pragma unroll
+    for (int i = 0; i < 8; ++i) {
+        const f32x2 z = (f32x2){lo16(v[i + W - 1]), hi16(v[i + W - 1])};
+        sv += z;
+        float rc = 1.0f / (float)W;
+        if (early) { const int pos = pos_w0 + i; const int cnt = (pos + 1 < W) ? pos + 1 : W; rc = __builtin_amdgcn_rcpf((float)cnt); }
+        const f32x2 o = sv * rc - z;
+        *(LAS unsigned*)(pap + i * PS) = pg8::cvt_pk_bf16(o[0], o[1]);
+        sv -= (f32x2){lo16(v[i]), hi16(v[i])};
+    }
+}
 
 struct MixP {
     const bf16_t* proj; bf16_t* merged; float* out;
@@ -429,8 +451,8 @@
 };
 struct MixC {
     bf16x8 wfa[2], wfi[2], wfp[4];
-    float cw0, cw1, cw2, cw3, cb, ba, bi, c7, bp;
-    int hf, fq, fr, nmt, Tc, wave;
+    float cw0, cw1, cw2, cw3, cb, ba, bi, c7, bp, psc;
+    int hf, fq, fr, g, nmt, Tc, wave;
     const LAS unsigned char* pxl;
     LAS unsigned char* paxw;
     const LAS unsigned char* paxr;
@@ -442,16 +464,30 @@
     LAS unsigned char* papw;
     LAS unsigned char* pcomp; LAS unsigned char* pcarry;
 };
-struct MixS2 { float av[2][4], bv[2][4], fl[2][4], pl[2][4], PA[2], PB[2], TA[2], TB[2], AW, BW; };
-
-template <int CB, int PAR>
-__device__ __forceinline__ void mixer_s1(const MixC& C, const int posc, float (&xc)[2][4]) {
-    const int hf = C.hf;
+
+template <int CB>
+__device__ __forceinline__ void mixer_chunk(LAS unsigned char* lds, const MixC& C, const int ck, const int posc,
+                                            const u32x4& sXL, const u32x4& sFL, const u32x4& sFP, const u32x4& sXP0, const u32x4& sXP1, const int srow, const int spc, const int xrow, const int xpc) {
+    constexpr int NB = (CB == 16) ? 80 : 16;
+    const int hf = C.hf, fq = C.fq;
+    float xc[2][4];
+#ifndef REP_S1
+#define REP_S1 1
+#endif
+#ifndef REP_S2
+#define REP_S2 1
+#endif
+#ifndef REP_S3
+#define REP_S3 1
+#endif
+    for (int rep1 = 0; rep1 < REP_S1; ++rep1) {
+    asm volatile("" ::: "memory");
     unsigned short xr[2][7];
 #pragma unroll
     for (int mi = 0; mi < 2; ++mi)
 #pragma unroll
         for (int i = 0; i < 7; ++i) xr[mi][i] = *(const LAS unsigned short*)(C.pxl + (CB + 16 * mi + i - 3) * XS);
+    typedef short v4s __attribute__((ext_vector_type(4)));
     v4s lo[4], hi[4];
 #pragma unroll
     for (int nn = 0; nn < 4; ++nn) { lo[nn] = __builtin_amdgcn_ds_read_tr16_b64_v4i16((LAS v4s*)(C.ptr + (CB - 16) * PS + 32 * nn)); hi[nn] = __builtin_amdgcn_ds_read_tr16_b64_v4i16((LAS v4s*)(C.ptr + (CB - 12) * PS + 32 * nn)); }
@@ -478,61 +514,62 @@
             a = (f32x2){xv[j + 1], xv[j + 2]} * C.cw1 + a; a = (f32x2){xv[j + 2], xv[j + 3]} * C.cw2 + a; a = (f32x2){xv[j + 3], xv[j + 4]} * C.cw3 + a;
             xc[mi][j] = a[0]; xc[mi][j + 1] = a[1];
             const unsigned pk = pg8::cvt_pk_bf16(a[0], a[1]);
-            *(LAS unsigned short*)(C.paxw + PAR * 64 * XS + (16 * mi + j) * XS) = (unsigned short)pk; *(LAS unsigned short*)(C.paxw + PAR * 64 * XS + (16 * mi + j + 1) * XS) = (unsigned short)(pk >> 16); }
+            *(LAS unsigned short*)(C.paxw + (16 * mi + j) * XS) = (unsigned short)pk; *(LAS unsigned short*)(C.paxw + (16 * mi + j + 1) * XS) = (unsigned short)(pk >> 16); }
     }
     if (16 * (C.wave & 3) < C.Tc) {
 #pragma unroll
         for (int nn = 0; nn < 4; ++nn) {
-            const unsigned p01 = pg8::cvt_pk_bf16(q[nn][0], q[nn][1]), p23 = pg8::cvt_pk_bf16(q[nn][2], q[nn][3]);
-            LAS unsigned char* pw = C.papw + PAR * 64 * PS + 32 * nn;
-            *(LAS unsigned short*)(pw) = (unsigned short)p01; *(LAS unsigned short*)(pw + PS) = (unsigned short)(p01 >> 16);
-            *(LAS unsigned short*)(pw + 2 * PS) = (unsigned short)p23; *(LAS unsigned short*)(pw + 3 * PS) = (unsigned short)(p23 >> 16);
-        }
-    }
-}
-
-template <int PAR>
-__device__ __forceinline__ void mixer_s2(const MixC& C, const int posc, const float (&xc)[2][4], MixS2& R) {
-    const int hf = C.hf, fq = C.fq;
-    bf16x8 afx[2][2], afp[2][4]; unsigned flr[2][4], fpr[2][4]; float LA[2], LB[2];
+            const unsigned p01 = cvt_pk_native(q[nn][0], q[nn][1]), p23 = cvt_pk_native(q[nn][2], q[nn][3]);
+            *(LAS unsigned short*)(C.papw + 32 * nn) = (unsigned short)p01; *(LAS unsigned short*)(C.papw + PS + 32 * nn) = (unsigned short)(p01 >> 16);
+            *(LAS unsigned short*)(C.papw + 2 * PS + 32 * nn) = (unsigned short)p23; *(LAS unsigned short*)(C.papw + 3 * PS + 32 * nn) = (unsigned short)(p23 >> 16);
+        }
+    }
+    }
+    MX_BAR();
+    float av[2][4], bv[2][4], fl[2][4], pl[2][4], PA[2], PB[2], TA[2], TB[2], LA[2], LB[2];
+    bf16x8 afx[2][2], afp[2][4]; unsigned flr[2][4], fpr[2][4];
+    for (int rep2 = 0; rep2 < REP_S2; ++rep2) {
+    asm volatile("" ::: "memory");
 #pragma unroll
     for (int mi = 0; mi < 2; ++mi) {
 #pragma unroll
-        for (int ks = 0; ks < 2; ++ks) afx[mi][ks] = *(const LAS bf16x8*)(C.paxr + PAR * 64 * XS + 16 * mi * XS + 64 * ks);
-#pragma unroll
-        for (int ks = 0; ks < 4; ++ks) afp[mi][ks] = *(const LAS bf16x8*)(C.papr + PAR * 64 * PS + 16 * mi * PS + 64 * ks);
+        for (int ks = 0; ks < 2; ++ks) afx[mi][ks] = *(const LAS bf16x8*)(C.paxr + 16 * mi * XS + 64 * ks);
+#pragma unroll
+        for (int ks = 0; ks < 4; ++ks) afp[mi][ks] = *(const LAS bf16x8*)(C.papr + 16 * mi * PS + 64 * ks);
 #pragma unroll
         for (int j = 0; j < 4; ++j) { flr[mi][j] = *(const LAS unsigned short*)(C.pfl + (16 * mi + j) * XS); fpr[mi][j] = *(const LAS unsigned short*)(C.pfl + (L_FP - L_FL) + (16 * mi + j) * XS); }
     }
     asm volatile("s_waitcnt lgkmcnt(0)" ::: "memory");
 #pragma unroll
     for (int mi = 0; mi < 2; ++mi) {
-        f32x4 accA = (f32x4){0.f, 0.f, 0.f, 0.f}, accB = accA, accP = accA;
-#pragma unroll
-        for (int ks = 0; ks < 2; ++ks) {
-            accA = __builtin_amdgcn_mfma_f32_16x16x32_bf16(afx[mi][ks], C.wfa[ks], accA, 0, 0, 0);
-            accB = __builtin_amdgcn_mfma_f32_16x16x32_bf16(afx[mi][ks], C.wfi[ks], accB, 0, 0, 0); }
-#pragma unroll
-        for (int ks = 0; ks < 4; ++ks) accP = __builtin_amdgcn_mfma_f32_16x16x32_bf16(afp[mi][ks], C.wfp[ks], accP, 0, 0, 0);
-#pragma unroll
-        for (int j = 0; j < 4; j += 2) {
-            const f32x2 za = (f32x2){accA[j], accA[j + 1]} + C.ba, zi = (f32x2){accB[j], accB[j + 1]} + C.bi;
-            const f32x2 da = (f32x2){__builtin_amdgcn_exp2f(za[0]), __builtin_amdgcn_exp2f(za[1])} + 1.0f, di = (f32x2){__builtin_amdgcn_exp2f(zi[0]), __builtin_amdgcn_exp2f(zi[1])} + 1.0f;
-            const f32x2 r = (f32x2){__builtin_amdgcn_rcpf(da[0]), __builtin_amdgcn_rcpf(da[1])}, ig = (f32x2){__builtin_amdgcn_rcpf(di[0]), __builtin_amdgcn_rcpf(di[1])};
-            const f32x2 la = r * C.c7;
-            const f32x2 a = (f32x2){__builtin_amdgcn_exp2f(la[0]), __builtin_amdgcn_exp2f(la[1])};
-            const f32x2 om = 1.0f - a * a;
-            f32x2 mult = (f32x2){__builtin_amdgcn_sqrtf(om[0]), __builtin_amdgcn_sqrtf(om[1])};
-            if (mi == 0 && j == 0) mult[0] = (posc == 0 && hf == 0 && fq == 0) ? 1.0f : mult[0];
-            const f32x2 bq = mult * (ig * (f32x2){xc[mi][j], xc[mi][j + 1]});
-            R.av[mi][j] = a[0]; R.av[mi][j + 1] = a[1]; R.bv[mi][j] = bq[0]; R.bv[mi][j + 1] = bq[1];
-            R.fl[mi][j] = __uint_as_float(flr[mi][j] << 16); R.fl[mi][j + 1] = __uint_as_float(flr[mi][j + 1] << 16);
-            const f32x2 pq = ((f32x2){accP[j], accP[j + 1]} + C.bp) * (f32x2){__uint_as_float(fpr[mi][j] << 16), __uint_as_float(fpr[mi][j + 1] << 16)};
-            R.pl[mi][j] = pq[0]; R.pl[mi][j + 1] = pq[1];
-        }
-        const bool mv = 2 * hf + mi < C.nmt;
-        LA[mi] = mv ? (R.av[mi][0] * R.av[mi][1]) * (R.av[mi][2] * R.av[mi][3]) : 1.0f;
-        LB[mi] = mv ? ((R.bv[mi][0] * R.av[mi][1] + R.bv[mi][1]) * R.av[mi][2] + R.bv[mi][2]) * R.av[mi][3] + R.bv[mi][3] : 0.0f;
+        {
+            f32x4 accA = (f32x4){0.f, 0.f, 0.f, 0.f}, accB = accA, accP = accA;
+#pragma unroll
+            for (int ks = 0; ks < 2; ++ks) {
+                accA = __builtin_amdgcn_mfma_f32_16x16x32_bf16(afx[mi][ks], C.wfa[ks], accA, 0, 0, 0);
+                accB = __builtin_amdgcn_mfma_f32_16x16x32_bf16(afx[mi][ks], C.wfi[ks], accB, 0, 0, 0); }
+#pragma unroll
+            for (int ks = 0; ks < 4; ++ks) accP = __builtin_amdgcn_mfma_f32_16x16x32_bf16(afp[mi][ks], C.wfp[ks], accP, 0, 0, 0);
+#pragma unroll
+            for (int j = 0; j < 4; j += 2) {
+                const f32x2 za = (f32x2){accA[j], accA[j + 1]} + C.ba, zi = (f32x2){accB[j], accB[j + 1]} + C.bi;
+                const f32x2 da = (f32x2){__builtin_amdgcn_exp2f(za[0]), __builtin_amdgcn_exp2f(za[1])} + 1.0f, di = (f32x2){__builtin_amdgcn_exp2f(zi[0]), __builtin_amdgcn_exp2f(zi[1])} + 1.0f;
+                const f32x2 r = (f32x2){__builtin_amdgcn_rcpf(da[0]), __builtin_amdgcn_rcpf(da[1])}, ig = (f32x2){__builtin_amdgcn_rcpf(di[0]), __builtin_amdgcn_rcpf(di[1])};
+                const f32x2 la = r * C.c7;
+                const f32x2 a = (f32x2){__builtin_amdgcn_exp2f(la[0]), __builtin_amdgcn_exp2f(la[1])};
+                const f32x2 om = 1.0f - a * a;
+                f32x2 mult = (f32x2){__builtin_amdgcn_sqrtf(om[0]), __builtin_amdgcn_sqrtf(om[1])};
+                if (mi == 0 && j == 0) mult[0] = (posc == 0 && hf == 0 && fq == 0) ? 1.0f : mult[0];
+                const f32x2 bq = mult * (ig * (f32x2){xc[mi][j], xc[mi][j + 1]});
+                av[mi][j] = a[0]; av[mi][j + 1] = a[1]; bv[mi][j] = bq[0]; bv[mi][j + 1] = bq[1];
+                fl[mi][j] = __uint_as_float(flr[mi][j] << 16); fl[mi][j + 1] = __uint_as_float(flr[mi][j + 1] << 16);
+                const f32x2 pq = ((f32x2){accP[j], accP[j + 1]} + C.bp) * (f32x2){__uint_as_float(fpr[mi][j] << 16), __uint_as_float(fpr[mi][j + 1] << 16)};
+                pl[mi][j] = pq[0]; pl[mi][j + 1] = pq[1];
+            }
+            const bool mv = 2 * hf + mi < C.nmt;
+            LA[mi] = mv ? (av[mi][0] * av[mi][1]) * (av[mi][2] * av[mi][3]) : 1.0f;
+            LB[mi] = mv ? ((bv[mi][0] * av[mi][1] + bv[mi][1]) * av[mi][2] + bv[mi][2]) * av[mi][3] + bv[mi][3] : 0.0f;
+        }
     }
     {
         const int fr = C.fr;
@@ -543,32 +580,40 @@
 #pragma unroll
         for (int mi = 0; mi < 2; ++mi) {
             const float p2a = A1[mi] * A0[mi], p2b = A1[mi] * B0[mi] + B1[mi], p3a = A2[mi] * p2a, p3b = A2[mi] * p2b + B2[mi];
-            R.TA[mi] = A3[mi] * p3a; R.TB[mi] = A3[mi] * p3b + B3[mi];
-            R.PA[mi] = fq == 0 ? 1.f : (fq == 1 ? A0[mi] : (fq == 2 ? p2a : p3a));
-            R.PB[mi] = fq == 0 ? 0.f : (fq == 1 ? B0[mi] : (fq == 2 ? p2b : p3b));
-        }
-    }
-    R.AW = R.TA[0] * R.TA[1]; R.BW = R.TB[0] * R.TA[1] + R.TB[1];
-    if (hf == 0 && fq == 0) { *(LAS f32x2*)(C.pcomp) = (f32x2){R.AW, R.BW}; }
-}
-
-__device__ __forceinline__ void mixer_s3(const MixC& C, const int ck, const MixS2& R) {
-    const int hf = C.hf, fq = C.fq;
-    const float hprev = *(const LAS float*)(C.pcarry + (ck & 1) * 256);
-    const f32x2 c0 = *(const LAS f32x2*)(C.pcomp);
-    asm volatile("s_waitcnt lgkmcnt(0)" ::: "memory");
-    const float hst = hf == 0 ? hprev : c0[0] * hprev + c0[1];
-    if (hf == 1 && fq == 0) *(LAS float*)(C.pcarry + ((ck + 1) & 1) * 256) = R.AW * hst + R.BW;
-#pragma unroll
-    for (int mi = 0; mi < 2; ++mi) {
-        const float hin = mi == 0 ? hst : R.TA[0] * hst + R.TB[0];
-        const float h0 = R.av[mi][0] * (R.PA[mi] * hin + R.PB[mi]) + R.bv[mi][0], h1 = R.av[mi][1] * h0 + R.bv[mi][1], h2 = R.av[mi][2] * h1 + R.bv[mi][2], h3 = R.av[mi][3] * h2 + R.bv[mi][3];
-        const f32x2 o01 = (f32x2){h0, h1} * (f32x2){R.fl[mi][0], R.fl[mi][1]} + (f32x2){R.pl[mi][0], R.pl[mi][1]}, o23 = (f32x2){h2, h3} * (f32x2){R.fl[mi][2], R.fl[mi][3]} + (f32x2){R.pl[mi][2], R.pl[mi][3]};
-        const unsigned p01 = pg8::cvt_pk_bf16(o01[0], o01[1]), p23 = pg8::cvt_pk_bf16(o23[0], o23[1]);
-        if (2 * hf + mi < C.nmt) {
-            *(LAS unsigned short*)(C.pout + (16 * mi + 0) * XS) = (unsigned short)p01; *(LAS unsigned short*)(C.pout + (16 * mi + 1) * XS) = (unsigned short)(p01 >> 16);
-            *(LAS unsigned short*)(C.pout + (16 * mi + 2) * XS) = (unsigned short)p23; *(LAS unsigned short*)(C.pout + (16 * mi + 3) * XS) = (unsigned short)(p23 >> 16); }
-    }
+            TA[mi] = A3[mi] * p3a; TB[mi] = A3[mi] * p3b + B3[mi];
+            PA[mi] = fq == 0 ? 1.f : (fq == 1 ? A0[mi] : (fq == 2 ? p2a : p3a));
+            PB[mi] = fq == 0 ? 0.f : (fq == 1 ? B0[mi] : (fq == 2 ? p2b : p3b));
+        }
+    }
+    }
+    const float AW = TA[0] * TA[1], BW = TB[0] * TA[1] + TB[1];
+    if (hf == 0 && fq == 0) { *(LAS f32x2*)(C.pcomp) = (f32x2){AW, BW}; }
+    MX_BAR();
+    for (int rep3 = 0; rep3 < REP_S3; ++rep3) {
+    asm volatile("" ::: "memory");
+        const float hprev = *(const LAS float*)(C.pcarry + (ck & 1) * 256);
+        const f32x2 c0 = *(const LAS f32x2*)(C.pcomp);
+        asm volatile("s_waitcnt lgkmcnt(0)" ::: "memory");
+        const float hst = hf == 0 ? hprev : c0[0] * hprev + c0[1];
+        if (hf == 1 && fq == 0) *(LAS float*)(C.pcarry + ((ck + 1) & 1) * 256) = AW * hst + BW;
+#pragma unroll
+        for (int mi = 0; mi < 2; ++mi) {
+            const float hin = mi == 0 ? hst : TA[0] * hst + TB[0];
+            const float h0 = av[mi][0] * (PA[mi] * hin + PB[mi]) + bv[mi][0], h1 = av[mi][1] * h0 + bv[mi][1], h2 = av[mi][2] * h1 + bv[mi][2], h3 = av[mi][3] * h2 + bv[mi][3];
+            const f32x2 o01 = (f32x2){h0, h1} * (f32x2){fl[mi][0], fl[mi][1]} + (f32x2){pl[mi][0], pl[mi][1]}, o23 = (f32x2){h2, h3} * (f32x2){fl[mi][2], fl[mi][3]} + (f32x2){pl[mi][2], pl[mi][3]};
+            const unsigned p01 = cvt_pk_native(o01[0], o01[1]), p23 = cvt_pk_native(o23[0], o23[1]);
+            if (2 * hf + mi < C.nmt) {
+                *(LAS unsigned short*)(C.pout + (16 * mi + 0) * XS) = (unsigned short)p01; *(LAS unsigned short*)(C.pout + (16 * mi + 1) * XS) = (unsigned short)(p01 >> 16);
+                *(LAS unsigned short*)(C.pout + (16 * mi + 2) * XS) = (unsigned short)p23; *(LAS unsigned short*)(C.pout + (16 * mi + 3) * XS) = (unsigned short)(p23 >> 16); }
+        }
+        *(LAS u32x4*)(lds + L_XLR + (NB + srow) * XS + spc * 16) = sXL; *(LAS u32x4*)(lds + L_FL + srow * XS + spc * 16) = sFL; *(LAS u32x4*)(lds + L_FP + srow * XS + spc * 16) = sFP;
+        *(LAS u32x4*)(lds + L_XPR + (NB + xrow) * PS + xpc * 16) = sXP0; *(LAS u32x4*)(lds + L_XPR + (NB + xrow + 32) * PS + xpc * 16) = sXP1;
+        if (NB == 80) {
+            if (srow >= 48) *(LAS u32x4*)(lds + L_XLR + (srow - 48) * XS + spc * 16) = sXL;
+            if (xrow >= 16) *(LAS u32x4*)(lds + L_XPR + (xrow - 16) * PS + xpc * 16) = sXP1;
+        }
+    }
+    MX_BAR();
 }
 
 __device__ __forceinline__ void mixer_item(LAS unsigned char* lds, const MixP& P, const int it, const int wave_s) {
@@ -590,8 +635,8 @@
     C.cw0 = P.conv_w[0 * D + d]; C.cw1 = P.conv_w[1 * D + d]; C.cw2 = P.conv_w[2 * D + d]; C.cw3 = P.conv_w[3 * D + d]; C.cb = P.conv_b[d];
     C.ba = -1.44269504088896341f * P.b_rg_a[d]; C.bi = -1.44269504088896341f * P.b_rg_i[d];
     C.c7 = P.lru_lambda[d];
-    C.bp = P.b_pool[g * 256 + (h & 3) * 64 + c16] * P.pool_scale[d];
-    C.hf = hf; C.fq = fq; C.fr = fr; C.nmt = nmt; C.Tc = Tc; C.wave = wave;
+    C.psc = P.pool_scale[d]; C.bp = P.b_pool[g * 256 + (h & 3) * 64 + c16] * C.psc;
+    C.hf = hf; C.fq = fq; C.fr = fr; C.g = g; C.nmt = nmt; C.Tc = Tc; C.wave = wave;
     C.pxl = lds + L_XLR + (32 * hf + 4 * fq) * XS + c16 * 2;
     C.paxw = lds + L_AX + (32 * hf + 4 * fq) * XS + c16 * 2;
     C.paxr = lds + L_AX + (32 * hf + fr) * XS + 16 * fq;
@@ -612,47 +657,25 @@
         *(LAS unsigned short*)(lds + L_XLR + (13 + r) * XS + c * 2) = (unsigned short)f2bf(v); }
     for (int e = tid; e < 15 * 128; e += NWAVES * 64) { const int r = e >> 7, c = e & 127; const float v = prm ? 0.f : P.state_pool[((size_t)b * 15 + r) * DPOOL + g * 128 + c];
         *(LAS unsigned short*)(lds + L_XPR + (1 + r) * PS + c * 2) = (unsigned short)f2bf(v); }
-    u32x4 hXL, hXP0, hXP1, sFL, sFP;
-#define MX_LOADH(tc_) do { const int tc = (tc_) < T ? (tc_) : (nck - 1) * 64; \
-        hXL = __builtin_nontemporal_load((const u32x4*)(P.proj + (size_t)M * P_XL + ((size_t)h * M + grow0 + tc + srow_c) * 64 + spc * 8)); \
-        const bf16_t* px = P.proj + (size_t)M * P_XP + ((size_t)g * M + grow0 + tc) * 128 + xpc * 8; \
-        hXP0 = *(const u32x4*)(px + (size_t)xrow_c0 * 128); hXP1 = *(const u32x4*)(px + (size_t)xrow_c1 * 128); } while (0)
-#define MX_LOADF(tc_) do { const int tc = (tc_) < T ? (tc_) : (nck - 1) * 64; const bf16_t* pr = P.proj + ((size_t)h * M + grow0 + tc + srow_c) * 64 + spc * 8; \
-        sFL = __builtin_nontemporal_load((const u32x4*)(pr + (size_t)M * P_FL)); sFP = __builtin_nontemporal_load((const u32x4*)(pr + (size_t)M * P_FP)); } while (0)
-#define MX_WRITEH(NB) do { *(LAS u32x4*)(lds + L_XLR + ((NB) + srow) * XS + spc * 16) = hXL; \
-        *(LAS u32x4*)(lds + L_XPR + ((NB) + xrow) * PS + xpc * 16) = hXP0; *(LAS u32x4*)(lds + L_XPR + ((NB) + xrow + 32) * PS + xpc * 16) = hXP1; \
-        if ((NB) == 80) { if (srow >= 48) *(LAS u32x4*)(lds + L_XLR + (srow - 48) * XS + spc * 16) = hXL; \
-                          if (xrow >= 16) *(LAS u32x4*)(lds + L_XPR + (xrow - 16) * PS + xpc * 16) = hXP1; } } while (0)
-#define MX_WRITEF() do { *(LAS u32x4*)(lds + L_FL + srow * XS + spc * 16) = sFL; *(LAS u32x4*)(lds + L_FP + srow * XS + spc * 16) = sFP; } while (0)
+    u32x4 sXL, sFL, sFP, sXP0, sXP1;
+#define MX_LOAD(tc) do { const bf16_t* pr = P.proj + ((size_t)h * M + grow0 + (tc) + srow_c) * 64 + spc * 8; \
+        sXL = __builtin_nontemporal_load((const u32x4*)(pr + (size_t)M * P_XL)); sFL = __builtin_nontemporal_load((const u32x4*)(pr + (size_t)M * P_FL)); sFP = __builtin_nontemporal_load((const u32x4*)(pr + (size_t)M * P_FP)); \
+        const bf16_t* px = P.proj + (size_t)M * P_XP + ((size_t)g * M + grow0 + (tc)) * 128 + xpc * 8; \
+        sXP0 = *(const u32x4*)(px + (size_t)xrow_c0 * 128); sXP1 = *(const u32x4*)(px + (size_t)xrow_c1 * 128); } while (0)
 #define MX_STORE(tc) do { if (srow < Tc) { const u32x4 o = *(const LAS u32x4*)(lds + L_OUT + srow * XS + spc * 16); \
         *(u32x4*)(P.merged + (size_t)(grow0 + (tc) + srow) * D + h * 64 + spc * 8) = o; } } while (0)
-    MX_LOADH(0); MX_LOADF(0); MX_WRITEH(16); MX_WRITEF();
-    MX_LOADH(64);
+    MX_LOAD(0);
+    *(LAS u32x4*)(lds + L_XLR + (16 + srow) * XS + spc * 16) = sXL; *(LAS u32x4*)(lds + L_FL + srow * XS + spc * 16) = sFL; *(LAS u32x4*)(lds + L_FP + srow * XS + spc * 16) = sFP;
+    *(LAS u32x4*)(lds + L_XPR + (16 + xrow) * PS + xpc * 16) = sXP0; *(LAS u32x4*)(lds + L_XPR + (16 + xrow + 32) * PS + xpc * 16) = sXP1;
     MX_BAR();
-    float xcA[2][4], xcB[2][4];
-    mixer_s1<16, 0>(C, pos0, xcA);
-    MX_BAR();
-    MX_WRITEH(80);
-    MX_BAR();
-    MixS2 R;
     for (int ck = 0; ck < nck; ck += 2) {
         const int tch = ck * 64;
-        MX_LOADH(tch + 128); MX_LOADF(tch + 64);
-        mixer_s2<0>(C, pos0 + tch, xcA, R);
-        if (ck + 1 < nck) mixer_s1<80, 1>(C, pos0 + tch + 64, xcB);
-        MX_BAR();
-        mixer_s3(C, ck, R);
-        MX_WRITEH(16); MX_WRITEF();
-        MX_BAR();
+        { const int tn = (ck + 1 < nck) ? tch + 64 : tch; MX_LOAD(tn); }
+        mixer_chunk<16>(lds, C, ck, pos0 + tch, sXL, sFL, sFP, sXP0, sXP1, srow, spc, xrow, xpc);
         MX_STORE(tch);
         if (ck + 1 < nck) {
-            MX_LOADH(tch + 192); MX_LOADF(tch + 128);
-            mixer_s2<1>(C, pos0 + tch + 64, xcB, R);
-            if (ck + 2 < nck) mixer_s1<16, 0>(C, pos0 + tch + 128, xcA);
-            MX_BAR();
-            mixer_s3(C, ck + 1, R);
-            MX_WRITEH(80); MX_WRITEF();
-            MX_BAR();
+            { const int tn = (ck + 2 < nck) ? tch + 128 : tch + 64; MX_LOAD(tn); }
+            mixer_chunk<80>(lds, C, ck + 1, pos0 + tch + 64, sXL, sFL, sFP, sXP0, sXP1, srow, spc, xrow, xpc);
             MX_STORE(tch + 64);
         }
     }
@@ -665,10 +688,7 @@
         if (hf == 0 && fq == 0) P.out[(prm ? O_LRU_P : O_LRU_S) + (size_t)b * D + d] = *(const LAS float*)(C.pcarry + (nck & 1) * 256);
     }
     MX_BAR();
-#undef MX_LOADH
-#undef MX_LOADF
-#undef MX_WRITEH
-#undef MX_WRITEF
+#undef MX_LOAD
 #undef MX_STORE
 }
 #undef MX_BAR
@@ -690,7 +710,7 @@
 struct XcdBarrier { unsigned* bar; unsigned x; volatile LAS unsigned* st; };
 __device__ __forceinline__ XcdBarrier xcd_barrier_post(unsigned* bar, volatile LAS unsigned* st) {
     XcdBarrier b; b.bar = bar; b.x = xb_xcc_id(); b.st = st;
-    if (threadIdx.x == 0) (void)xb_add(&bar[XB_XCNT(b.x)], 1u);
+    if (threadIdx.x == 0) { const unsigned o = xb_add(&bar[XB_XCNT(b.x)], 1u); st[3] = (o == 0u) ? 1u : 0u; }
     return b;
 }
 __device__ __forceinline__ void xcd_barrier_complete(unsigned* bar, unsigned x, unsigned& nloc, unsigned& nx) {
@@ -715,23 +735,20 @@
         __builtin_amdgcn_s_waitcnt(0);
         unsigned nloc = b.st[0], nx = b.st[1];
         if (nloc == 0u) { xcd_barrier_complete(bar, b.x, nloc, nx); b.st[0] = nloc; b.st[1] = nx; }
-        const unsigned old = xb_add(&bar[XB_XSUB(b.x)], 1u);
-        const unsigned gen = old / nloc;
-        if (old + 1u == (gen + 1u) * nloc) {
+        const unsigned gen = b.st[2]; b.st[2] = gen + 1u;
+        const bool leader = b.st[3] != 0u;
+        (void)__hip_atomic_fetch_add(&bar[XB_XSUB(b.x)], 1u, __ATOMIC_RELAXED, __HIP_MEMORY_SCOPE_AGENT);
+        if (leader) {
+            const unsigned want = (gen + 1u) * nloc;
+            XB_SPIN(xb_ld(&bar[XB_XSUB(b.x)]) < want, bar);
             __builtin_amdgcn_fence(__ATOMIC_RELEASE, "agent");
             asm volatile("s_waitcnt vmcnt(0)" ::: "memory");
-            const unsigned og = xb_add(&bar[XB_TOP], 1u);
-            const unsigned tg = og / nx;
-            if (og + 1u == (tg + 1u) * nx) xb_add(&bar[XB_TOPGEN], 1u);
-            else XB_SPIN(xb_ld(&bar[XB_TOPGEN]) == tg, bar);
-            __builtin_amdgcn_fence(__ATOMIC_ACQUIRE, "agent");
-            xb_add(&bar[XB_XGEN(b.x)], 1u);
-            asm volatile("s_waitcnt vmcnt(0)" ::: "memory");
-        } else {
-            XB_SPIN(xb_ld(&bar[XB_XGEN(b.x)]) == gen, bar);
-            __builtin_amdgcn_fence(__ATOMIC_ACQUIRE, "agent");
-            asm volatile("s_waitcnt vmcnt(0)" ::: "memory");
-        }
+            (void)__hip_atomic_fetch_add(&bar[XB_TOP], 1u, __ATOMIC_RELAXED, __HIP_MEMORY_SCOPE_AGENT);
+        }
+        { const unsigned wantt = (gen + 1u) * nx;
+          XB_SPIN(xb_ld(&bar[XB_TOP]) < wantt, bar); }
+        __builtin_amdgcn_fence(__ATOMIC_ACQUIRE, "agent");
+        asm volatile("s_waitcnt vmcnt(0)" ::: "memory");
     }
     __syncthreads();
 }
```

New measurement: 743.1 us, median of 2. Within noise of the previous version (-0.7%).
